# Kernel tuning notes

Hardware: AMD Instinct MI355X
Metric: run time of the kernel (lower is better)

The kernel has to match this reference:

```python
"""One inference step of a hybrid diffusion / flow-matching trunk (DEPTH layers, same weights for both groups).

Each layer (shared by context and latent tokens):
  adaLN modulation: (shift, scale, gate) x 2 = SiLU(cond) @ w_mod[l] + b_mod[l]; cond = c for latent
  tokens, c_ctx for context tokens.
  Sub-layer 1 (sandwich RMSNorm): h = RMSNorm(x)*(1+scale)+shift, ONE combined input projection whose
  columns are partitioned among three parallel head groups:
    - multi-head latent attention (8 heads): low-rank compressed q and kv, decoupled rotary key;
      2-D axial rotary on latent tokens (row = t // GRID_W, col = t % GRID_W), no position on context.
      Context queries see context keys; latent queries see [all context keys | all latent keys] in one softmax.
    - Fourier group (4 channel groups of 128): Re(2-D DFT over (positions, group channels)).
    - RWKV-7 group (8 heads of 64): bidirectional delta-rule state scan with data-dependent decay;
      latent scans start from the final context state of the same direction.
  outputs concatenated -> ONE output projection -> RMSNorm -> gate -> residual add.
  Sub-layer 2 (sandwich RMSNorm): gated MLP with a centred depthwise width-3 convolution over positions
  between the up-projection and the activation.

Inputs:
  x_prompt        (BATCH, SEQ, D_MODEL)          context tokens of group (i)
  x_sample        (DEC_BATCH, DEC_SEQ, D_MODEL)  noisy latent tokens of group (ii)
  cache_mla_ckv   (DEC_BATCH, DEPTH, PAST_LEN, KV_LORA)   normalised compressed context kv
  cache_mla_krope (DEC_BATCH, DEPTH, PAST_LEN, MLA_ROPE)  context decoupled keys (unrotated)
  state_rwkv      (DEC_BATCH, DEPTH, 2, RWKV_HEADS, RWKV_HEAD_DIM, RWKV_HEAD_DIM)
                  final context scan states [forward, backward], layout [value, key]
  c               (DEC_BATCH, D_MODEL)   conditioning vectors of group (ii)
  c_ctx           (D_MODEL,)             learned context modulation vector
  weights stacked over DEPTH (see setup_inputs).
Returns (y_prompt, y_sample, new_mla_ckv, new_mla_krope, new_rwkv_state):
  y_prompt        (BATCH, SEQ, D_MODEL)
  y_sample        (DEC_BATCH, DEC_SEQ, D_MODEL)
  new_mla_ckv     (BATCH, DEPTH, SEQ, KV_LORA)
  new_mla_krope   (BATCH, DEPTH, SEQ, MLA_ROPE)
  new_rwkv_state  (BATCH, DEPTH, 2, RWKV_HEADS, RWKV_HEAD_DIM, RWKV_HEAD_DIM)
"""
import math
import jax, jax.numpy as jnp
from jax import lax
import numpy as np

D_MODEL = 2048
BATCH = 16
SEQ = 256
DEPTH = 4
DEC_BATCH = 4
DEC_SEQ = 1024
PAST_LEN = 256

GRID_W = 64
MLA_HEADS = 8
MLA_NOPE = 128
MLA_ROPE = 64
MLA_V = 128
Q_LORA = 512
KV_LORA = 256
MLA_WIDTH = MLA_HEADS * MLA_V
FNET_GROUPS = 4
FNET_GROUP_DIM = 128
FNET_WIDTH = FNET_GROUPS * FNET_GROUP_DIM
RWKV_HEADS = 8
RWKV_HEAD_DIM = 64
RWKV_WIDTH = RWKV_HEADS * RWKV_HEAD_DIM
W_LORA = 64
A_LORA = 64
G_LORA = 128
MIX_WIDTH = MLA_WIDTH + FNET_WIDTH + RWKV_WIDTH
IN_SIZES = (Q_LORA, KV_LORA, MLA_ROPE, FNET_WIDTH, 3 * RWKV_WIDTH, W_LORA, A_LORA, G_LORA)
IN_WIDTH = Q_LORA + KV_LORA + MLA_ROPE + FNET_WIDTH + 3 * RWKV_WIDTH + W_LORA + A_LORA + G_LORA
D_FF = 5632
CONV_W = 3
QUERY_BLOCK = 128
ROPE_BASE = 10000.0
EPS = 1e-6
GN_EPS = 64e-5
DECAY_SCALE = math.exp(-0.5)


def _split(x, sizes):
    idx = np.cumsum(sizes)[:-1].tolist()
    return jnp.split(x, idx, axis=-1)


def rmsnorm(x, g):
    x32 = x.astype(jnp.float32)
    y = x32 * lax.rsqrt(jnp.mean(x32 * x32, axis=-1, keepdims=True) + EPS)
    return (y * g.astype(jnp.float32)).astype(x.dtype)


def dwconv3(x, w):
    xp = jnp.pad(x, ((0, 0), (1, 1), (0, 0)))
    return xp[:, :-2] * w[0] + xp[:, 1:-1] * w[1] + xp[:, 2:] * w[2]


def rope_tables(T, dtype):
    rows = T // GRID_W
    t = jnp.arange(rows * GRID_W)
    row = (t // GRID_W).astype(jnp.float32)
    col = (t % GRID_W).astype(jnp.float32)
    n = MLA_ROPE // 4
    inv = ROPE_BASE ** (-jnp.arange(n, dtype=jnp.float32) / n)
    ang = jnp.concatenate([row[:, None] * inv, col[:, None] * inv], axis=-1)
    return jnp.cos(ang).astype(dtype), jnp.sin(ang).astype(dtype)


def apply_rope(x, cos, sin):
    half = MLA_ROPE // 2
    x1, x2 = x[..., :half], x[..., half:]
    return jnp.concatenate([x1 * cos - x2 * sin, x1 * sin + x2 * cos], axis=-1)


def up_kv(c_kv, w_ukv):
    B, T, _ = c_kv.shape
    kv = (c_kv @ w_ukv).reshape(B, T, MLA_HEADS, MLA_NOPE + MLA_V)
    return kv[..., :MLA_NOPE], kv[..., MLA_NOPE:]


def block_attention(q_nope, q_rope, k_nope, k_rope, v):
    B, Tq, H, _ = q_nope.shape
    nb = Tq // QUERY_BLOCK
    scale = (MLA_NOPE + MLA_ROPE) ** -0.5

    def one_block(qs):
        qn, qr = qs
        s = jnp.einsum('bqhd,bkhd->bhqk', qn, k_nope) + jnp.einsum('bqhd,bkd->bhqk', qr, k_rope)
        p = jax.nn.softmax(s.astype(jnp.float32) * scale, axis=-1).astype(v.dtype)
        return jnp.einsum('bhqk,bkhd->bqhd', p, v)

    qn = q_nope.reshape(B, nb, QUERY_BLOCK, H, MLA_NOPE).swapaxes(0, 1)
    qr = q_rope.reshape(B, nb, QUERY_BLOCK, H, MLA_ROPE).swapaxes(0, 1)
    out = lax.map(one_block, (qn, qr))
    return out.swapaxes(0, 1).reshape(B, Tq, H * MLA_V)


def fourier_mix(xf):
    B, T, _ = xf.shape
    z = xf.astype(jnp.float32).reshape(B, T, FNET_GROUPS, FNET_GROUP_DIM)
    out = jnp.fft.fft2(z, axes=(1, 3), norm='ortho').real
    return out.reshape(B, T, FNET_WIDTH).astype(xf.dtype)


def rwkv_scan(r, w, kt, v, kh, a, s0):
    def step(S, inp):
        r_t, w_t, k_t, v_t, kh_t, a_t = inp
        sk = jnp.einsum('bhvk,bhk->bhv', S, kh_t)
        S = (S * w_t[:, :, None, :] - sk[..., None] * (a_t * kh_t)[:, :, None, :]
             + v_t[..., None] * k_t[:, :, None, :])
        return S, jnp.einsum('bhvk,bhk->bhv', S, r_t)

    xs = tuple(jnp.moveaxis(t, 1, 0) for t in (r, w, kt, v, kh, a))
    S, ys = lax.scan(step, s0, xs)
    return jnp.moveaxis(ys, 0, 1), S


def rwkv_mix(rkv, w_lo, a_lo, g_lo, p, s0_f, s0_b):
    B, T, _ = rkv.shape
    f32 = jnp.float32
    r, k, v = jnp.split(dwconv3(rkv, p['rwkv_conv']).astype(f32), 3, axis=-1)
    w_lo, a_lo, g_lo = w_lo.astype(f32), a_lo.astype(f32), g_lo.astype(f32)
    w = jnp.exp(-DECAY_SCALE * jax.nn.sigmoid(
        p['rwkv_w0'][:, None, None, :] + jnp.einsum('btr,drc->dbtc', jnp.tanh(w_lo), p['rwkv_w2'])))
    a = jax.nn.sigmoid(p['rwkv_a0'][:, None, None, :] + jnp.einsum('btr,drc->dbtc', a_lo, p['rwkv_a2']))
    g = jax.nn.sigmoid(g_lo) @ p['rwkv_g2']

    def heads(t):
        return t.reshape(t.shape[:-1] + (RWKV_HEADS, RWKV_HEAD_DIM))

    kappa = heads(k * p['rwkv_k_k'])
    kh = kappa * lax.rsqrt(jnp.sum(kappa * kappa, axis=-1, keepdims=True) + EPS)
    kt = heads(k * (1.0 + (a - 1.0) * p['rwkv_k_a']))
    rh, vh, wh, ah = heads(r), heads(v), heads(w), heads(a)
    y_f, S_f = rwkv_scan(rh, wh[0], kt[0], vh, kh, ah[0], s0_f.astype(f32))

    def flip(t):
        return t[:, ::-1]

    y_b, S_b = rwkv_scan(flip(rh), flip(wh[1]), flip(kt[1]), flip(vh), flip(kh), flip(ah[1]),
                         s0_b.astype(f32))
    y = y_f + flip(y_b)
    mu = jnp.mean(y, axis=-1, keepdims=True)
    var = jnp.mean((y - mu) ** 2, axis=-1, keepdims=True)
    yn = ((y - mu) * lax.rsqrt(var + GN_EPS)).reshape(B, T, RWKV_WIDTH) * p['rwkv_gn_g'] + p['rwkv_gn_b']
    bonus = jnp.sum(rh[None] * kt * heads(p['rwkv_r_k']), axis=-1, keepdims=True).sum(0) * vh
    out = (yn + bonus.reshape(B, T, RWKV_WIDTH)) * g
    return out.astype(rkv.dtype), S_f, S_b


def mixers(h, p, ctx, rope):
    B, T, _ = h.shape
    q_dn, kv_dn, k_rope, xf, rkv, w_lo, a_lo, g_lo = _split(h @ p['w_in'], IN_SIZES)
    q = (rmsnorm(q_dn, p['g_q_norm']) @ p['w_uq']).reshape(B, T, MLA_HEADS, MLA_NOPE + MLA_ROPE)
    q_nope, q_rope = q[..., :MLA_NOPE], q[..., MLA_NOPE:]
    c_kv = rmsnorm(kv_dn, p['g_kv_norm'])
    k_nope, v = up_kv(c_kv, p['w_ukv'])
    if ctx is None:
        k_nope_all, k_rope_all, v_all = k_nope, k_rope, v
        s0_f = jnp.zeros((B, RWKV_HEADS, RWKV_HEAD_DIM, RWKV_HEAD_DIM), jnp.float32)
        s0_b = s0_f
    else:
        ctx_ckv, ctx_krope, s0_f, s0_b = ctx
        cos, sin = rope
        q_rope = apply_rope(q_rope, cos[:, None], sin[:, None])
        k_rope_lat = apply_rope(k_rope, cos, sin)
        ck_nope, cv = up_kv(ctx_ckv.astype(h.dtype), p['w_ukv'])
        k_nope_all = jnp.concatenate([ck_nope, k_nope], axis=1)
        k_rope_all = jnp.concatenate([ctx_krope.astype(h.dtype), k_rope_lat], axis=1)
        v_all = jnp.concatenate([cv, v], axis=1)
    attn = block_attention(q_nope, q_rope, k_nope_all, k_rope_all, v_all)
    four = fourier_mix(xf)
    rw, S_f, S_b = rwkv_mix(rkv, w_lo, a_lo, g_lo, p, s0_f, s0_b)
    mix = jnp.concatenate([attn, four, rw], axis=-1)
    return mix, (c_kv, k_rope, S_f, S_b)


def conv_ffn(h, p):
    u = dwconv3(h @ p['ffn_w_up'], p['ffn_conv']) + p['ffn_conv_b']
    gate, val = jnp.split(u, 2, axis=-1)
    return (jax.nn.silu(gate) * val) @ p['ffn_w_down']


def trunk_layer(x, mod, p, ctx, rope):
    sh1, sc1, g1, sh2, sc2, g2 = jnp.split(mod[:, None, :].astype(x.dtype), 6, axis=-1)
    h = rmsnorm(x, p['g_pre_mix']) * (1.0 + sc1) + sh1
    mix, side = mixers(h, p, ctx, rope)
    x = x + g1 * rmsnorm(mix @ p['w_out'], p['g_post_mix'])
    h = rmsnorm(x, p['g_pre_ffn']) * (1.0 + sc2) + sh2
    x = x + g2 * rmsnorm(conv_ffn(h, p), p['g_post_ffn'])
    return x, side


def setup_inputs(seed: int = 0) -> dict:
    key = jax.random.key(seed)
    ks = jax.random.split(key, 40)

    def nrm(i, shape, scale):
        return jax.random.normal(ks[i], shape, jnp.float32) * scale

    L = DEPTH
    R = RWKV_WIDTH
    return {
        'x_prompt': nrm(0, (BATCH, SEQ, D_MODEL), 1.0),
        'x_sample': nrm(1, (DEC_BATCH, DEC_SEQ, D_MODEL), 1.0),
        'cache_mla_ckv': nrm(2, (DEC_BATCH, L, PAST_LEN, KV_LORA), 1.0),
        'cache_mla_krope': nrm(3, (DEC_BATCH, L, PAST_LEN, MLA_ROPE), 1.0),
        'state_rwkv': nrm(4, (DEC_BATCH, L, 2, RWKV_HEADS, RWKV_HEAD_DIM, RWKV_HEAD_DIM), 0.1),
        'c': nrm(5, (DEC_BATCH, D_MODEL), 1.0),
        'c_ctx': nrm(6, (D_MODEL,), 1.0),
        'w_mod': nrm(7, (L, D_MODEL, 6 * D_MODEL), 0.5 * D_MODEL ** -0.5),
        'b_mod': nrm(8, (L, 6 * D_MODEL), 0.01),
        'g_pre_mix': 1.0 + nrm(9, (L, D_MODEL), 0.05),
        'g_post_mix': 1.0 + nrm(10, (L, D_MODEL), 0.05),
        'g_pre_ffn': 1.0 + nrm(11, (L, D_MODEL), 0.05),
        'g_post_ffn': 1.0 + nrm(12, (L, D_MODEL), 0.05),
        'w_in': nrm(13, (L, D_MODEL, IN_WIDTH), D_MODEL ** -0.5),
        'g_q_norm': 1.0 + nrm(14, (L, Q_LORA), 0.05),
        'w_uq': nrm(15, (L, Q_LORA, MLA_HEADS * (MLA_NOPE + MLA_ROPE)), Q_LORA ** -0.5),
        'g_kv_norm': 1.0 + nrm(16, (L, KV_LORA), 0.05),
        'w_ukv': nrm(17, (L, KV_LORA, MLA_HEADS * (MLA_NOPE + MLA_V)), KV_LORA ** -0.5),
        'rwkv_conv': nrm(18, (L, CONV_W, 3 * R), CONV_W ** -0.5),
        'rwkv_w0': nrm(19, (L, 2, R), 1.0),
        'rwkv_w2': nrm(20, (L, 2, W_LORA, R), 0.5 * W_LORA ** -0.5),
        'rwkv_a0': nrm(21, (L, 2, R), 0.5),
        'rwkv_a2': nrm(22, (L, 2, A_LORA, R), 0.5 * A_LORA ** -0.5),
        'rwkv_g2': nrm(23, (L, G_LORA, R), G_LORA ** -0.5),
        'rwkv_k_k': 0.85 + nrm(24, (L, R), 0.05),
        'rwkv_k_a': 1.0 + nrm(25, (L, R), 0.05),
        'rwkv_r_k': nrm(26, (L, R), 0.1),
        'rwkv_gn_g': 1.0 + nrm(27, (L, R), 0.05),
        'rwkv_gn_b': nrm(28, (L, R), 0.01),
        'w_out': nrm(29, (L, MIX_WIDTH, D_MODEL), MIX_WIDTH ** -0.5),
        'ffn_w_up': nrm(30, (L, D_MODEL, 2 * D_FF), D_MODEL ** -0.5),
        'ffn_conv': nrm(31, (L, CONV_W, 2 * D_FF), CONV_W ** -0.5),
        'ffn_conv_b': nrm(32, (L, 2 * D_FF), 0.01),
        'ffn_w_down': nrm(33, (L, D_FF, D_MODEL), D_FF ** -0.5),
    }


def reference(x_prompt, x_sample, cache_mla_ckv, cache_mla_krope, state_rwkv, c, c_ctx,
              w_mod, b_mod, g_pre_mix, g_post_mix, g_pre_ffn, g_post_ffn,
              w_in, g_q_norm, w_uq, g_kv_norm, w_ukv,
              rwkv_conv, rwkv_w0, rwkv_w2, rwkv_a0, rwkv_a2, rwkv_g2,
              rwkv_k_k, rwkv_k_a, rwkv_r_k, rwkv_gn_g, rwkv_gn_b,
              w_out, ffn_w_up, ffn_conv, ffn_conv_b, ffn_w_down):
    rope = rope_tables(x_sample.shape[1], x_sample.dtype)
    xp, xs = x_prompt, x_sample
    ckv_out, krope_out, state_out = [], [], []
    for l in range(DEPTH):
        p = {
            'g_pre_mix': g_pre_mix[l], 'g_post_mix': g_post_mix[l],
            'g_pre_ffn': g_pre_ffn[l], 'g_post_ffn': g_post_ffn[l],
            'w_in': w_in[l], 'g_q_norm': g_q_norm[l], 'w_uq': w_uq[l],
            'g_kv_norm': g_kv_norm[l], 'w_ukv': w_ukv[l],
            'rwkv_conv': rwkv_conv[l], 'rwkv_w0': rwkv_w0[l], 'rwkv_w2': rwkv_w2[l],
            'rwkv_a0': rwkv_a0[l], 'rwkv_a2': rwkv_a2[l], 'rwkv_g2': rwkv_g2[l],
            'rwkv_k_k': rwkv_k_k[l], 'rwkv_k_a': rwkv_k_a[l], 'rwkv_r_k': rwkv_r_k[l],
            'rwkv_gn_g': rwkv_gn_g[l], 'rwkv_gn_b': rwkv_gn_b[l],
            'w_out': w_out[l], 'ffn_w_up': ffn_w_up[l], 'ffn_conv': ffn_conv[l],
            'ffn_conv_b': ffn_conv_b[l], 'ffn_w_down': ffn_w_down[l],
        }
        mod_ctx = jax.nn.silu(c_ctx)[None, :] @ w_mod[l] + b_mod[l]
        mod_lat = jax.nn.silu(c) @ w_mod[l] + b_mod[l]
        xp, (ckv, kr, s_f, s_b) = trunk_layer(xp, mod_ctx, p, None, None)
        ckv_out.append(ckv)
        krope_out.append(kr)
        state_out.append(jnp.stack([s_f, s_b], axis=1))
        ctx = (cache_mla_ckv[:, l], cache_mla_krope[:, l], state_rwkv[:, l, 0], state_rwkv[:, l, 1])
        xs, _ = trunk_layer(xs, mod_lat, p, ctx, rope)
    new_mla_ckv = jnp.stack(ckv_out, axis=1)
    new_mla_krope = jnp.stack(krope_out, axis=1)
    new_rwkv_state = jnp.stack(state_out, axis=1)
    return (xp, xs, new_mla_ckv, new_mla_krope, new_rwkv_state)
```

## Files before the change

### kernel.hip

```cpp
#include <hip/hip_runtime.h>
#include <cstdio>
#include <cstdint>
namespace pg8 {
#define PG8_LAS __attribute__((address_space(3)))
typedef unsigned short bf16_t;
typedef short bf16x8 __attribute__((ext_vector_type(8)));
typedef float f32x4 __attribute__((ext_vector_type(4)));
typedef unsigned u32x4 __attribute__((ext_vector_type(4)));
constexpr int BM = 256, BK = 64, HALF = 128, HTB = HALF * BK * 2  , STAGE_BYTES = 8 * HTB, NXCD = 8, WGM = 8;

__host__ __device__ __forceinline__ int lds_byte(int r, int c) { const int st = (r >> 4) * 2 + (c >> 5), rr = r & 15, cc = c & 31, ob = rr * 64 + cc * 2; return st * 1024 + (ob ^ (((ob >> 9) & 1) << 5)); }
__host__ __device__ __forceinline__ void stage_rc(int b, int& R, int& C) { const int st = b / 1024, sb = b % 1024, swz = sb ^ (((sb >> 9) & 1) << 5); R = (st >> 1) * 16 + swz / 64; C = (st & 1) * 32 + (swz % 64) / 2; }
__host__ __device__ __forceinline__ int perm32(int rho) { const int n = rho >> 4, i = rho & 15; return 8 * (i >> 2) + 4 * n + (i & 3); }

struct Unit { int pm, pn; };
struct Gemm { const bf16_t* A; const bf16_t* Bt; int M, N, K; };

struct StaticOrder {
    int nM, nN, nwg, G, c;
    __host__ __device__ void init(int M, int N, int G_, int c_) { nM = M / BM; nN = N / BM; nwg = nM * nN; G = G_; c = c_; }
    __host__ __device__ bool next(int i, Unit& u) const {
        const long L = (long)i * G + c; if (L >= nwg) return false;
        int wgid = (int)L; { const int q = nwg / NXCD, r = nwg % NXCD, xcd = wgid % NXCD, off = wgid / NXCD; wgid = (xcd < r ? xcd * (q + 1) : r * (q + 1) + (xcd - r) * q) + off; }
        const int nig = WGM * nN, gid = wgid / nig, fm = gid * WGM, gsz = (nM - fm) < WGM ? (nM - fm) : WGM;
        u.pm = fm + ((wgid % nig) % gsz); u.pn = (wgid % nig) / gsz; return true;
    }
    __device__ __forceinline__ void a_ready(const Unit&) const {}
    __device__ __forceinline__ void done(const Unit&) const {}
};

__device__ __forceinline__ unsigned cvt_pk_bf16(float lo, float hi) { unsigned r; asm volatile("v_cvt_pk_bf16_f32 %0, %1, %2" : "=v"(r) : "v"(lo), "v"(hi)); return r; }
typedef float f32x2 __attribute__((ext_vector_type(2)));
struct EpiF32 {
    static constexpr bool PERM = false, AFTER_DRAIN = false;
    float* C; int ldc; const float* bias;
    __device__ __forceinline__ void operator()(const f32x4 (&acc)[2][2][4][2], const Unit& u, int wr, int wc, int fr, int fq) const {
        const int row0 = u.pm * BM + wr * 64 + fr, col0 = u.pn * BM + wc * 32 + 4 * fq;
        f32x4 bv[2][2];
#pragma unroll
        for (int bj = 0; bj < 2; ++bj)
#pragma unroll
            for (int n = 0; n < 2; ++n) bv[bj][n] = bias ? *(const f32x4*)(bias + col0 + bj * HALF + n * 16) : (f32x4){0.f, 0.f, 0.f, 0.f};
#pragma unroll
        for (int ai = 0; ai < 2; ++ai)
#pragma unroll
            for (int m = 0; m < 4; ++m) { float* rowp = C + (size_t)(row0 + ai * HALF + m * 16) * ldc + col0;
#pragma unroll
                for (int bj = 0; bj < 2; ++bj)
#pragma unroll
                    for (int n = 0; n < 2; ++n) *(f32x4*)(rowp + bj * HALF + n * 16) = acc[ai][bj][m][n] + bv[bj][n]; }
    }
};
struct EpiAny {
    static constexpr bool PERM = true, AFTER_DRAIN = false;
    void* O; int ldc; int f32;
    __device__ __forceinline__ void operator()(const f32x4 (&acc)[2][2][4][2], const Unit& u, int wr, int wc, int fr, int fq) const {
        const int row0 = u.pm * BM + wr * 64 + fr, col0 = u.pn * BM + wc * 32 + 8 * fq;
        if (f32) {
#pragma unroll
            for (int ai = 0; ai < 2; ++ai)
#pragma unroll
                for (int m = 0; m < 4; ++m) { float* rowp = (float*)O + (size_t)(row0 + ai * HALF + m * 16) * ldc + col0;
#pragma unroll
                    for (int bj = 0; bj < 2; ++bj) { *(f32x4*)(rowp + bj * HALF) = acc[ai][bj][m][0]; *(f32x4*)(rowp + bj * HALF + 4) = acc[ai][bj][m][1]; } }
        } else {
#pragma unroll
            for (int ai = 0; ai < 2; ++ai)
#pragma unroll
                for (int m = 0; m < 4; ++m) { bf16_t* rowp = (bf16_t*)O + (size_t)(row0 + ai * HALF + m * 16) * ldc + col0;
#pragma unroll
                    for (int bj = 0; bj < 2; ++bj) { const f32x4 v0 = acc[ai][bj][m][0], v1 = acc[ai][bj][m][1];
                        u32x4 w; w.x = cvt_pk_bf16(v0[0], v0[1]); w.y = cvt_pk_bf16(v0[2], v0[3]); w.z = cvt_pk_bf16(v1[0], v1[1]); w.w = cvt_pk_bf16(v1[2], v1[3]);
                        *(u32x4*)(rowp + bj * HALF) = w; } }
        }
    }
};
template <class Epi, class Sched, bool ALIGN_EPI = false, bool SP2 = false>
__device__ __forceinline__ void gemm_phase(PG8_LAS unsigned char* lds, const Gemm g, const Sched& S, const Epi& E) {
    int tid_ = threadIdx.x; asm volatile("" : "+v"(tid_));
    const int tid = tid_, wid = __builtin_amdgcn_readfirstlane(tid >> 6), lane = tid & 63, wr = wid >> 2, wc = wid & 3, fr = lane & 15, fq = lane >> 4;
    const int K = g.K, nt = K / BK;
    unsigned voffA[2], voffB[2];
#pragma unroll
    for (int i = 0; i < 2; ++i) { int R, C; stage_rc(tid * 16 + i * 8192, R, C); const int Rb = Epi::PERM ? ((R & ~31) + perm32(R & 31)) : R;
        voffA[i] = (unsigned)(R * K + C) * 2u; voffB[i] = (unsigned)(Rb * K + C) * 2u; }
    const size_t kstep = (size_t)(BK * 2);
    const size_t hstep = (size_t)HALF * K * 2;
    const size_t tstep = 2 * hstep;
    const unsigned ldsw = (unsigned)wid * 1024u;
    const int aoff = lds_byte(wr * 64 + fr, fq * 8), boff = lds_byte(wc * 32 + fr, fq * 8);
#define PG8_SA(b, h) (((b) * 2 + (h)) * HTB)
#define PG8_SB(b, h) ((4 + (b) * 2 + (h)) * HTB)
#define PG8_STAGE(bufoff, gbase, voff) do { _Pragma("unroll") for (int _i = 0; _i < 2; ++_i) \
        __builtin_amdgcn_global_load_lds((const unsigned*)((const char*)(gbase) + (voff)[_i]), (PG8_LAS unsigned*)(lds + (bufoff) + ldsw + _i * 8192), 16, 0, 0); } while (0)
#define PG8_LDA(dst, b, h) do { _Pragma("unroll") for (int m = 0; m < 4; ++m) _Pragma("unroll") for (int k = 0; k < 2; ++k) dst[m][k] = *(const PG8_LAS bf16x8*)(lds + PG8_SA(b, h) + aoff + m * 2048 + k * 1024); } while (0)
#define PG8_LDB(dst, b, h) do { _Pragma("unroll") for (int n = 0; n < 2; ++n) _Pragma("unroll") for (int k = 0; k < 2; ++k) dst[n][k] = *(const PG8_LAS bf16x8*)(lds + PG8_SB(b, h) + boff + n * 2048 + k * 1024); } while (0)
#define PG8_MMA(ai, bj, At, Bt) do { __builtin_amdgcn_s_setprio(1); _Pragma("unroll") for (int m = 0; m < 4; ++m) _Pragma("unroll") for (int n = 0; n < 2; ++n) _Pragma("unroll") for (int k = 0; k < 2; ++k) \
        acc[ai][bj][m][n] = __builtin_amdgcn_mfma_f32_16x16x32_bf16(Bt[n][k], At[m][k], acc[ai][bj][m][n], 0, 0, 0); __builtin_amdgcn_s_setprio(0); } while (0)
#define PG8_WAIT_V(n) asm volatile("s_waitcnt vmcnt(" #n ")" ::: "memory")
#define PG8_WAIT_L(n) asm volatile("s_waitcnt lgkmcnt(" #n ")" ::: "memory")
#define PG8_BAR __builtin_amdgcn_s_barrier()
#define PG8_SCHED __builtin_amdgcn_sched_barrier(0)
    Unit cur, nxt; int ui = 0;
    if (!S.next(0, cur)) return;
    f32x4 acc[2][2][4][2];
#pragma unroll
    for (int a = 0; a < 2; ++a)
#pragma unroll
        for (int b = 0; b < 2; ++b)
#pragma unroll
            for (int m = 0; m < 4; ++m)
#pragma unroll
                for (int n = 0; n < 2; ++n) acc[a][b][m][n] = (f32x4){0.f, 0.f, 0.f, 0.f};
    bf16x8 At[4][2], B0[2][2], B1[2][2];
    const char* cA = (const char*)g.A + (size_t)cur.pm * tstep; const char* cB = (const char*)g.Bt + (size_t)cur.pn * tstep;
    S.a_ready(cur);
    if constexpr (SP2) {
        PG8_STAGE(PG8_SB(0, 0), cB, voffB); PG8_STAGE(PG8_SB(0, 1), cB + hstep, voffB); PG8_STAGE(PG8_SA(0, 0), cA, voffA); PG8_STAGE(PG8_SA(0, 1), cA + hstep, voffA);
        if (wr == 1) PG8_BAR;
        PG8_WAIT_V(2); PG8_BAR;
        PG8_STAGE(PG8_SB(1, 0), cB + kstep, voffB); PG8_STAGE(PG8_SA(1, 0), cA + kstep, voffA); PG8_STAGE(PG8_SB(1, 1), cB + hstep + kstep, voffB);
        PG8_WAIT_V(6); PG8_BAR;
    } else {
        PG8_STAGE(PG8_SB(0, 0), cB, voffB); PG8_STAGE(PG8_SA(0, 0), cA, voffA); PG8_STAGE(PG8_SB(0, 1), cB + hstep, voffB); PG8_STAGE(PG8_SA(0, 1), cA + hstep, voffA);
        if (wr == 1) PG8_BAR;
        PG8_WAIT_V(4); PG8_BAR;
        PG8_STAGE(PG8_SB(1, 0), cB + kstep, voffB); PG8_STAGE(PG8_SA(1, 0), cA + kstep, voffA); PG8_STAGE(PG8_SB(1, 1), cB + hstep + kstep, voffB);
        PG8_WAIT_V(6); PG8_BAR;
    }
    for (;;) {
        const bool has_next = S.next(ui + 1, nxt);
        const char* nA = has_next ? (const char*)g.A + (size_t)nxt.pm * tstep : cA; const char* nB = has_next ? (const char*)g.Bt + (size_t)nxt.pn * tstep : cB;
        for (int t = 0; t < nt; t += 2) {
            const bool last = (t == nt - 2);
            const char* a1 = cA + (size_t)(t + 1) * kstep;
            const char* a2 = last ? nA : cA + (size_t)(t + 2) * kstep; const char* b2 = last ? nB : cB + (size_t)(t + 2) * kstep;
            const char* a3 = a2 + kstep; const char* b3 = b2 + kstep;
            if (last && has_next) S.a_ready(nxt);
            if constexpr (SP2) {
            PG8_LDB(B0, 0, 0); PG8_LDB(B1, 0, 1); PG8_SCHED; PG8_LDA(At, 0, 0); PG8_STAGE(PG8_SA(1, 1), a1 + hstep, voffA);
            PG8_WAIT_V(8); PG8_WAIT_L(0); PG8_BAR; PG8_MMA(0, 0, At, B0); PG8_MMA(0, 1, At, B1); PG8_BAR; PG8_SCHED;
            PG8_LDA(At, 0, 1); PG8_STAGE(PG8_SB(0, 0), b2, voffB); PG8_STAGE(PG8_SB(0, 1), b2 + hstep, voffB); PG8_STAGE(PG8_SA(0, 0), a2, voffA);
            PG8_WAIT_V(8); PG8_WAIT_L(0); PG8_BAR; PG8_MMA(1, 0, At, B0); PG8_MMA(1, 1, At, B1); PG8_BAR; PG8_SCHED;
            PG8_LDB(B0, 1, 0); PG8_LDB(B1, 1, 1); PG8_SCHED; PG8_LDA(At, 1, 0); PG8_STAGE(PG8_SA(0, 1), a2 + hstep, voffA);
            PG8_WAIT_V(8); PG8_WAIT_L(0); PG8_BAR; PG8_MMA(0, 0, At, B0); PG8_MMA(0, 1, At, B1); PG8_BAR; PG8_SCHED;
            PG8_LDA(At, 1, 1); PG8_STAGE(PG8_SB(1, 0), b3, voffB); PG8_STAGE(PG8_SB(1, 1), b3 + hstep, voffB); PG8_STAGE(PG8_SA(1, 0), a3, voffA);
            PG8_WAIT_V(8); PG8_WAIT_L(0); PG8_BAR; PG8_MMA(1, 0, At, B0); PG8_MMA(1, 1, At, B1); PG8_BAR; PG8_SCHED;
            } else {
            PG8_LDB(B0, 0, 0); PG8_SCHED; PG8_LDA(At, 0, 0); PG8_STAGE(PG8_SA(1, 1), a1 + hstep, voffA);
            PG8_WAIT_L(8); PG8_BAR; PG8_WAIT_L(0); PG8_MMA(0, 0, At, B0); PG8_BAR; PG8_SCHED;
            PG8_LDB(B1, 0, 1); PG8_STAGE(PG8_SB(0, 0), b2, voffB);
            PG8_BAR; PG8_WAIT_L(0); PG8_MMA(0, 1, At, B1); PG8_BAR;
            PG8_LDA(At, 0, 1); PG8_STAGE(PG8_SA(0, 0), a2, voffA);
            PG8_BAR; PG8_WAIT_L(0); PG8_MMA(1, 0, At, B0); PG8_BAR; PG8_SCHED;
            PG8_STAGE(PG8_SB(0, 1), b2 + hstep, voffB);
            PG8_WAIT_V(6); PG8_BAR; PG8_MMA(1, 1, At, B1); PG8_BAR;
            PG8_LDB(B0, 1, 0); PG8_SCHED; PG8_LDA(At, 1, 0); PG8_STAGE(PG8_SA(0, 1), a2 + hstep, voffA);
            PG8_WAIT_L(8); PG8_BAR; PG8_WAIT_L(0); PG8_MMA(0, 0, At, B0); PG8_BAR; PG8_SCHED;
            PG8_LDB(B1, 1, 1); PG8_STAGE(PG8_SB(1, 0), b3, voffB);
            PG8_BAR; PG8_WAIT_L(0); PG8_MMA(0, 1, At, B1); PG8_BAR;
            PG8_LDA(At, 1, 1); PG8_STAGE(PG8_SA(1, 0), a3, voffA);
            PG8_BAR; PG8_WAIT_L(0); PG8_MMA(1, 0, At, B0); PG8_BAR; PG8_SCHED;
            PG8_STAGE(PG8_SB(1, 1), b3 + hstep, voffB);
            PG8_WAIT_V(6); PG8_BAR; PG8_MMA(1, 1, At, B1); PG8_BAR;
            }
        }
        if constexpr (ALIGN_EPI) { if (wr == 0) PG8_BAR; }
        if constexpr (!Epi::AFTER_DRAIN) { E(acc, cur, wr, wc, fr, fq); S.done(cur); }
        if (!has_next) break;
#pragma unroll
        for (int a = 0; a < 2; ++a)
#pragma unroll
            for (int b = 0; b < 2; ++b)
#pragma unroll
                for (int m = 0; m < 4; ++m)
#pragma unroll
                    for (int n = 0; n < 2; ++n) acc[a][b][m][n] = (f32x4){0.f, 0.f, 0.f, 0.f};
        cur = nxt; cA = nA; cB = nB; ++ui;
        if constexpr (ALIGN_EPI) { if (wr == 1) PG8_BAR; }
    }
    PG8_WAIT_V(0);
    if constexpr (!ALIGN_EPI) { if (wr == 0) PG8_BAR; }
    PG8_BAR;
    if constexpr (Epi::AFTER_DRAIN) { E.fused(acc, cur, wr, wc, fr, fq, lds, wid, lane); S.done(cur); }
#undef PG8_SA
#undef PG8_SB
#undef PG8_STAGE
#undef PG8_LDA
#undef PG8_LDB
#undef PG8_MMA
#undef PG8_WAIT_V
#undef PG8_WAIT_L
#undef PG8_BAR
#undef PG8_SCHED
}
}

constexpr int DM = 2048, NTOK = 8192, NCTX = 4096, DEPTH = 4, NIN = 34;
constexpr int INW = 3136, INP = 3328;
constexpr int OFF_KV = 512, OFF_KR = 768, OFF_XF = 832, OFF_RKV = 1344, OFF_WLO = 2880, OFF_ALO = 2944, OFF_GLO = 3008;
constexpr int DFF = 5632, UPN = 11264, KVROWS = 9216, LORAN = 2560, QW = 1536;
constexpr float EPS = 1e-6f, GN_EPS = 64e-5f, DECAY_SCALE = 0.6065306597126334f;
enum { I_XP = 0, I_XS, I_CKV, I_CKR, I_ST, I_C, I_CCTX, I_WMOD, I_BMOD, I_GPREMIX, I_GPOSTMIX, I_GPREFFN, I_GPOSTFFN, I_WIN, I_GQ, I_WUQ, I_GKV, I_WUKV,
       I_RCONV, I_RW0, I_RW2, I_RA0, I_RA2, I_RG2, I_RKK, I_RKA, I_RRK, I_GNG, I_GNB, I_WOUT, I_WUP, I_FCONV, I_FCONVB, I_WDOWN };
constexpr size_t OUT_X = 0, OUT_CKV = (size_t)NTOK * DM, OUT_KR = OUT_CKV + (size_t)16 * 4 * 256 * 256, OUT_ST = OUT_KR + (size_t)16 * 4 * 256 * 64, OUT_END = OUT_ST + (size_t)16 * 4 * 2 * 8 * 64 * 64;

constexpr size_t A256(size_t x) { return (x + 255) & ~(size_t)255; }
constexpr size_t WS_CTL = 0, CTL_BYTES = 1u << 20;
constexpr size_t WS_MOD   = WS_CTL + CTL_BYTES;
constexpr size_t WS_ROPE  = WS_MOD + A256((size_t)4 * 5 * 12288 * 4);
constexpr size_t WS_P256  = WS_ROPE + A256((size_t)2 * 1024 * 32 * 4);
constexpr size_t WS_P1024 = WS_P256 + A256((size_t)256 * 512 * 2);
constexpr size_t WS_MBD   = WS_P1024 + A256((size_t)1024 * 2048 * 2);
constexpr size_t WS_WL    = WS_MBD + A256((size_t)1024 * 512 * 2);
constexpr size_t WS_WIN   = WS_WL + A256((size_t)4 * LORAN * 256 * 2);
constexpr size_t WS_WUQ   = WS_WIN + A256((size_t)4 * INP * DM * 2);
constexpr size_t WS_WUKV  = WS_WUQ + A256((size_t)4 * QW * 512 * 2);
constexpr size_t WS_WOUT  = WS_WUKV + A256((size_t)4 * 2048 * 256 * 2);
constexpr size_t WS_WUP   = WS_WOUT + A256((size_t)4 * DM * DM * 2);
constexpr size_t WS_WDN   = WS_WUP + A256((size_t)4 * UPN * DM * 2);
constexpr size_t WS_H     = WS_WDN + A256((size_t)4 * DM * DFF * 2);
constexpr size_t WS_PROJ  = WS_H + A256((size_t)NTOK * DM * 2);
constexpr size_t WS_QN    = WS_PROJ + A256((size_t)NTOK * INP * 4);
constexpr size_t WS_CKVA  = WS_QN + A256((size_t)NTOK * 512 * 2);
constexpr size_t WS_KR    = WS_CKVA + A256((size_t)KVROWS * 256 * 2);
constexpr size_t WS_XF    = WS_KR + A256((size_t)KVROWS * 64 * 2);
constexpr size_t WS_AL    = WS_XF + A256((size_t)NTOK * 512 * 2);
constexpr size_t WS_RC    = WS_AL + A256((size_t)NTOK * 256 * 2);
constexpr size_t WS_KC    = WS_RC + A256((size_t)NTOK * 512 * 4);
constexpr size_t WS_VC    = WS_KC + A256((size_t)NTOK * 512 * 4);
constexpr size_t WS_NK    = WS_VC + A256((size_t)NTOK * 512 * 4);
constexpr size_t WS_Q     = WS_NK + A256((size_t)NTOK * 8 * 4);
constexpr size_t WS_KV    = WS_Q + A256((size_t)NTOK * QW * 2);
constexpr size_t WS_LORA  = WS_KV + A256((size_t)KVROWS * 2048 * 2);
constexpr size_t WS_Y     = WS_LORA + A256((size_t)NTOK * LORAN * 4);
constexpr size_t WS_YF    = WS_Y + A256((size_t)NTOK * 1024 * 2);
constexpr size_t WS_YB    = WS_YF + A256((size_t)NTOK * 512 * 4);
constexpr size_t WS_BON   = WS_YB + A256((size_t)NTOK * 512 * 4);
constexpr size_t WS_MIX   = WS_BON + A256((size_t)2 * NTOK * 8 * 4);
constexpr size_t WS_O     = WS_MIX + A256((size_t)NTOK * DM * 2);
constexpr size_t WS_U     = WS_O + A256((size_t)NTOK * DM * 4);
constexpr size_t WS_ACT   = WS_U + A256((size_t)NTOK * UPN * 2);
constexpr size_t WS_END   = WS_ACT + A256((size_t)NTOK * DFF * 2);
constexpr int CW_TMO = 0, CW_CODE = 1, CW_QUEUE = 64  , CW_BAR = 4096;
constexpr int NPHASES = 2 + 11 * DEPTH;
constexpr int RING_OFF = 0, RING_BYTES = 131072, LDSCTL_OFF = RING_BYTES, MISC_OFF = LDSCTL_OFF + 320, LDS_BYTES = 147456, NWAVES = 8;

#define GAS __attribute__((address_space(1)))
#define LAS __attribute__((address_space(3)))
typedef unsigned short bf16;
typedef unsigned v4u __attribute__((ext_vector_type(4)));
typedef unsigned v2u __attribute__((ext_vector_type(2)));
typedef float f32x4 __attribute__((ext_vector_type(4)));
typedef float f32x2 __attribute__((ext_vector_type(2)));
typedef float f32x16 __attribute__((ext_vector_type(16)));
typedef short bf16x8 __attribute__((ext_vector_type(8)));
typedef short s16x4 __attribute__((ext_vector_type(4)));
typedef GAS unsigned gu32;
#define RLX_AGENT __ATOMIC_RELAXED, __HIP_MEMORY_SCOPE_AGENT
#define LDS_WAIT() asm volatile("s_waitcnt lgkmcnt(0)" ::: "memory")
#define VM_WAIT() asm volatile("s_waitcnt vmcnt(0)" ::: "memory")
#define SBAR() __builtin_amdgcn_sched_barrier(0)
__device__ __forceinline__ unsigned cvtpk(float lo, float hi) { unsigned r; asm volatile("v_cvt_pk_bf16_f32 %0, %1, %2" : "=v"(r) : "v"(lo), "v"(hi)); return r; }
__device__ __forceinline__ bf16 f2bf(float f) { return (bf16)(cvtpk(f, 0.f) & 0xffffu); }
__device__ __forceinline__ float bf2f(short s) { return __uint_as_float(((unsigned)(unsigned short)s) << 16); }
__device__ __forceinline__ float wave_sum(float v) {
#pragma unroll
    for (int o = 1; o < 64; o <<= 1) v += __shfl_xor(v, o);
    return v;
}
template <int CTRL> __device__ __forceinline__ float dpp_mov(float x) { return __int_as_float(__builtin_amdgcn_update_dpp(0, __float_as_int(x), CTRL, 0xf, 0xf, true)); }
__device__ __forceinline__ float allred16(float x) {
    x += dpp_mov<0xB1>(x);
    x += dpp_mov<0x4E>(x);
    x += dpp_mov<0x141>(x);
    x += dpp_mov<0x140>(x);
    return x;
}
__device__ __forceinline__ float sigmoidf_(float x) { return 1.0f / (1.0f + __expf(-x)); }
#define XB_TMO      128
#define XB_XCNT(j)  (256  + 64 * (j))
#define XB_XSUB(j)  (1280 + 64 * (j))
#define XB_XGEN(j)  (2304 + 64 * (j))
#define XB_TOP      3328
#define XB_TOPGEN   3392
#define XCD_BAR_WORDS 3456
#define XB_SPIN_CAP (1u << 18)

__device__ __forceinline__ unsigned xb_ld(unsigned* p)              { return __hip_atomic_load(p, __ATOMIC_RELAXED, __HIP_MEMORY_SCOPE_AGENT); }
__device__ __forceinline__ unsigned xb_add(unsigned* p, unsigned v) { return __hip_atomic_fetch_add(p, v, __ATOMIC_RELAXED, __HIP_MEMORY_SCOPE_AGENT); }
__device__ __forceinline__ unsigned xb_xcc_id() { return (unsigned)__builtin_amdgcn_s_getreg((3 << 11) | 20) & 0xFu; }
#define XB_SPIN(cond, bar) do { unsigned _sp = 0; while (cond) { __builtin_amdgcn_s_sleep(1); \
    if ((++_sp & 255u) == 0u) { if (xb_ld(&(bar)[XB_TMO])) break; if (_sp > XB_SPIN_CAP) { atomicAdd(&(bar)[XB_TMO], 1u); break; } } } } while (0)

struct XcdBarrier {
    unsigned* bar; unsigned x;
    volatile LAS unsigned* st;
};

__device__ __forceinline__ XcdBarrier xcd_barrier_post(unsigned* bar, volatile LAS unsigned* st) {
    XcdBarrier b; b.bar = bar; b.x = xb_xcc_id(); b.st = st;
    if (threadIdx.x == 0) (void)xb_add(&bar[XB_XCNT(b.x)], 1u);
    return b;
}
__device__ __forceinline__ void xcd_barrier_complete(unsigned* bar, unsigned x, unsigned& nloc, unsigned& nx) {
    const unsigned G = gridDim.x * gridDim.y * gridDim.z;
    unsigned sum, cnt, mine, sp = 0u;
    for (;;) {
        sum = 0u; cnt = 0u; mine = 0u;
#pragma unroll
        for (unsigned j = 0; j < 16; ++j) { const unsigned c = xb_ld(&bar[XB_XCNT(j)]); sum += c; cnt += (c > 0u) ? 1u : 0u; mine = (j == x) ? c : mine; }
        if (sum == G) break;
        __builtin_amdgcn_s_sleep(1);
        if ((++sp & 255u) == 0u) { if (xb_ld(&bar[XB_TMO])) break; if (sp > XB_SPIN_CAP) { atomicAdd(&bar[XB_TMO], 1u); break; } }
    }
    nloc = mine > 0u ? mine : 1u; nx = cnt > 0u ? cnt : 1u;
}

__device__ __forceinline__ void xcd_barrier(const XcdBarrier& b) {
    asm volatile("s_waitcnt vmcnt(0)" ::: "memory");
    __syncthreads();
    if (threadIdx.x == 0) {
        unsigned* bar = b.bar;
        __builtin_amdgcn_s_waitcnt(0);
        unsigned nloc = b.st[0], nx = b.st[1];
        if (nloc == 0u) { xcd_barrier_complete(bar, b.x, nloc, nx); b.st[0] = nloc; b.st[1] = nx; }
        const unsigned old = xb_add(&bar[XB_XSUB(b.x)], 1u);
        const unsigned gen = old / nloc;
        if (old + 1u == (gen + 1u) * nloc) {
            __builtin_amdgcn_fence(__ATOMIC_RELEASE, "agent");
            asm volatile("s_waitcnt vmcnt(0)" ::: "memory");
            const unsigned og = xb_add(&bar[XB_TOP], 1u);
            const unsigned tg = og / nx;
            if (og + 1u == (tg + 1u) * nx) xb_add(&bar[XB_TOPGEN], 1u);
            else XB_SPIN(xb_ld(&bar[XB_TOPGEN]) == tg, bar);
            __builtin_amdgcn_fence(__ATOMIC_ACQUIRE, "agent");
            xb_add(&bar[XB_XGEN(b.x)], 1u);
            asm volatile("s_waitcnt vmcnt(0)" ::: "memory");
        } else {
            XB_SPIN(xb_ld(&bar[XB_XGEN(b.x)]) == gen, bar);
            __builtin_amdgcn_fence(__ATOMIC_ACQUIRE, "agent");
            asm volatile("s_waitcnt vmcnt(0)" ::: "memory");
        }
    }
    __syncthreads();
}

struct Frame {
    LAS unsigned char* lds;
    volatile LAS unsigned* MISC;
    gu32* ctl;
    int tid, lane, wave, vcu, G;
    const float* const* in;
    float* out; unsigned char* ws;
};
#define WSP(T, off) ((T*)(F.ws + (off)))

__device__ __forceinline__ void p0_transpose_item(const float* W, int K, int N, bf16* WT, LAS float* scr, int item, int lane) {
    const int nblk = N / 32, kb = item / nblk, nb = item % nblk, k0 = 64 * kb, n0 = 32 * nb;
#pragma unroll 8
    for (int i = 0; i < 32; ++i) { const int kk = 2 * i + (lane >> 5); scr[kk * 33 + (lane & 31)] = W[(size_t)(k0 + kk) * N + n0 + (lane & 31)]; }
    LDS_WAIT(); asm volatile("" ::: "memory");
    const int c = lane & 7;
#pragma unroll
    for (int j = 0; j < 4; ++j) { const int n = (lane >> 3) + 8 * j; const LAS float* s = scr + (8 * c) * 33 + n;
        v4u o; o.x = cvtpk(s[0 * 33], s[1 * 33]); o.y = cvtpk(s[2 * 33], s[3 * 33]); o.z = cvtpk(s[4 * 33], s[5 * 33]); o.w = cvtpk(s[6 * 33], s[7 * 33]);
        *(GAS v4u*)(WT + (size_t)(n0 + n) * K + k0 + 8 * c) = o; }
    LDS_WAIT(); asm volatile("" ::: "memory");
}
__device__ __forceinline__ void p0_prologue(Frame& F) {
    LAS float* scr = (LAS float*)(F.lds + RING_OFF + F.wave * 16384);
    const int gw = F.vcu * NWAVES + F.wave, NGW = F.G * NWAVES;
    constexpr int I_IN = (DM / 64) * (INW / 32), I_UQ = (512 / 64) * (QW / 32), I_UKV = (256 / 64) * (2048 / 32), I_OUT = (DM / 64) * (DM / 32), I_UP = (DM / 64) * (UPN / 32), I_DN = (DFF / 64) * (DM / 32);
    constexpr int I_LAYER = I_IN + I_UQ + I_UKV + I_OUT + I_UP + I_DN;
    for (int it = gw; it < DEPTH * I_LAYER; it += NGW) {
        const int l = it / I_LAYER; int r = it % I_LAYER;
        if (r < I_IN) { p0_transpose_item(F.in[I_WIN] + (size_t)l * DM * INW, DM, INW, WSP(bf16, WS_WIN) + (size_t)l * INP * DM, scr, r, F.lane); continue; } r -= I_IN;
        if (r < I_UQ) { p0_transpose_item(F.in[I_WUQ] + (size_t)l * 512 * QW, 512, QW, WSP(bf16, WS_WUQ) + (size_t)l * QW * 512, scr, r, F.lane); continue; } r -= I_UQ;
        if (r < I_UKV) { p0_transpose_item(F.in[I_WUKV] + (size_t)l * 256 * 2048, 256, 2048, WSP(bf16, WS_WUKV) + (size_t)l * 2048 * 256, scr, r, F.lane); continue; } r -= I_UKV;
        if (r < I_OUT) { p0_transpose_item(F.in[I_WOUT] + (size_t)l * DM * DM, DM, DM, WSP(bf16, WS_WOUT) + (size_t)l * DM * DM, scr, r, F.lane); continue; } r -= I_OUT;
        if (r < I_UP) { p0_transpose_item(F.in[I_WUP] + (size_t)l * DM * UPN, DM, UPN, WSP(bf16, WS_WUP) + (size_t)l * UPN * DM, scr, r, F.lane); continue; } r -= I_UP;
        p0_transpose_item(F.in[I_WDOWN] + (size_t)l * DFF * DM, DFF, DM, WSP(bf16, WS_WDN) + (size_t)l * DM * DFF, scr, r, F.lane);
    }
    const long gt = (long)F.vcu * 512 + F.tid, NGT = (long)F.G * 512;
    for (long i = gt; i < (long)DEPTH * (INP - INW) * DM / 8; i += NGT) { const int l = (int)(i / ((INP - INW) * DM / 8)); const long r = i % ((INP - INW) * DM / 8);
        *(v4u*)(WSP(bf16, WS_WIN) + (size_t)l * INP * DM + (size_t)INW * DM + r * 8) = (v4u){0u, 0u, 0u, 0u}; }
    for (long i = gt; i < (long)DEPTH * LORAN * 256; i += NGT) { const int l = (int)(i / (LORAN * 256)), n = (int)((i / 256) % LORAN), k = (int)(i & 255);
        float v = 0.f;
        if (n < 1024) { if (k < 64) v = F.in[I_RW2][(((size_t)l * 2 + (n >> 9)) * 64 + k) * 512 + (n & 511)]; }
        else if (n < 2048) { if (k >= 64 && k < 128) v = F.in[I_RA2][(((size_t)l * 2 + ((n - 1024) >> 9)) * 64 + (k - 64)) * 512 + (n & 511)]; }
        else { if (k >= 128) v = F.in[I_RG2][((size_t)l * 128 + (k - 128)) * 512 + (n - 2048)]; }
        WSP(bf16, WS_WL)[i] = f2bf(v); }
    for (long i = gt; i < 1024 * 512; i += NGT) { const int n = (int)(i >> 9), k = (int)(i & 511), g = n >> 8, j = n & 255, g2 = k >> 7, c = k & 127;
        float v = 0.f; if (g == g2) { const int m = (c * (j & 127)) & 127; v = (j < 128) ? cospif((float)m * (1.0f / 64.0f)) : sinpif((float)m * (1.0f / 64.0f)); }
        WSP(bf16, WS_MBD)[i] = f2bf(v); }
    for (long i = gt; i < 256 * 512; i += NGT) { const int tp = (int)(i >> 9), t = (int)(i & 511), m = (tp * (t & 255)) & 255; const float sc = 0.005524271728019903f;
        const float v = (t < 256) ? cospif((float)m * (1.0f / 128.0f)) : -sinpif((float)m * (1.0f / 128.0f)); WSP(bf16, WS_P256)[i] = f2bf(v * sc); }
    for (long i = gt; i < 1024 * 2048; i += NGT) { const int tp = (int)(i >> 11), t = (int)(i & 2047), m = (tp * (t & 1023)) & 1023; const float sc = 0.0027621358640099515f;
        const float v = (t < 1024) ? cospif((float)m * (1.0f / 512.0f)) : -sinpif((float)m * (1.0f / 512.0f)); WSP(bf16, WS_P1024)[i] = f2bf(v * sc); }
    for (long i = gt; i < 1024 * 32; i += NGT) { const int t = (int)(i >> 5), ii = (int)(i & 31); const float pos = (ii < 16) ? (float)(t >> 6) : (float)(t & 63);
        const float inv = exp2f(-(float)(ii & 15) * (13.287712379549449f / 16.0f)); const float ang = pos * inv;
        WSP(float, WS_ROPE)[i] = cosf(ang); WSP(float, WS_ROPE)[1024 * 32 + i] = sinf(ang); }
    {
        LAS float* sc = (LAS float*)(F.lds);
        LAS float* red = (LAS float*)(F.lds + 40960);
        bool have = false;
        for (int it = F.vcu; it < DEPTH * 96; it += F.G) {
            if (!have) { __syncthreads();
                for (int i = F.tid; i < 5 * 2048; i += 512) { const int cd = i >> 11, k = i & 2047; const float x = (cd == 0) ? F.in[I_CCTX][k] : F.in[I_C][(cd - 1) * 2048 + k]; sc[i] = x * sigmoidf_(x); }
                __syncthreads(); have = true; }
            const int l = it / 96, ch = it % 96, kh = F.lane >> 5, c4 = F.lane & 31;
            const float* wp = F.in[I_WMOD] + (size_t)l * DM * 12288 + (size_t)ch * 128 + 4 * c4;
            f32x4 a0 = {0.f, 0.f, 0.f, 0.f}, a1 = a0, a2 = a0, a3 = a0, a4 = a0;
#pragma unroll 8
            for (int i = 0; i < 128; ++i) { const int k = 256 * F.wave + 2 * i + kh; const f32x4 wv = *(const f32x4*)(wp + (size_t)k * 12288);
                a0 += wv * sc[k]; a1 += wv * sc[2048 + k]; a2 += wv * sc[4096 + k]; a3 += wv * sc[6144 + k]; a4 += wv * sc[8192 + k]; }
            const int part = F.wave * 2 + kh;
            *(LAS f32x4*)(red + (part * 5 + 0) * 128 + 4 * c4) = a0; *(LAS f32x4*)(red + (part * 5 + 1) * 128 + 4 * c4) = a1; *(LAS f32x4*)(red + (part * 5 + 2) * 128 + 4 * c4) = a2;
            *(LAS f32x4*)(red + (part * 5 + 3) * 128 + 4 * c4) = a3; *(LAS f32x4*)(red + (part * 5 + 4) * 128 + 4 * c4) = a4;
            __syncthreads();
            for (int i = F.tid; i < 640; i += 512) { const int cd = i >> 7, col = i & 127; float s = F.in[I_BMOD][(size_t)l * 12288 + ch * 128 + col];
#pragma unroll
                for (int p = 0; p < 16; ++p) s += red[(p * 5 + cd) * 128 + col];
                WSP(float, WS_MOD)[((size_t)l * 5 + cd) * 12288 + ch * 128 + col] = s; }
            __syncthreads();
        }
    }
}

template <int MODE> __device__ __forceinline__ void norm_phase(Frame& F, int l) {
    LAS float* vA = (LAS float*)(F.lds); LAS float* vB = vA + 2048; LAS float* vC = vB + 2048;
    const float* MOD = WSP(float, WS_MOD);
    const bool doh = (MODE != 2) || (l < DEPTH - 1);
    for (int ch = F.vcu; ch < NTOK / 32; ch += F.G) {
        const int row0 = 32 * ch, cond = row0 < NCTX ? 0 : 1 + ((row0 - NCTX) >> 10);
        __syncthreads();
        { const int col = 4 * F.tid;
          if (MODE != 0) { const float* gate = MOD + ((size_t)l * 5 + cond) * 12288 + (MODE == 1 ? 4096 : 10240) + col; const float* gp = F.in[MODE == 1 ? I_GPOSTMIX : I_GPOSTFFN] + (size_t)l * DM + col;
              *(LAS f32x4*)(vA + col) = *(const f32x4*)gate * *(const f32x4*)gp; }
          if (doh) { const int ln = (MODE == 2) ? l + 1 : l; const float* mb = MOD + ((size_t)ln * 5 + cond) * 12288;
              const float* gpre = F.in[MODE == 1 ? I_GPREFFN : I_GPREMIX] + (size_t)ln * DM + col;
              const float* scp = mb + (MODE == 1 ? 8192 : 2048) + col; const float* shp = mb + (MODE == 1 ? 6144 : 0) + col;
              *(LAS f32x4*)(vB + col) = *(const f32x4*)gpre * (*(const f32x4*)scp + 1.0f); *(LAS f32x4*)(vC + col) = *(const f32x4*)shp; } }
        __syncthreads();
        for (int rr = 0; rr < 4; ++rr) {
            const int row = row0 + 4 * F.wave + rr;
            float* xrow = F.out + OUT_X + (size_t)row * DM;
            f32x4 x[8];
            if (MODE == 0) { const float* src = row < NCTX ? F.in[I_XP] + (size_t)row * DM : F.in[I_XS] + (size_t)(row - NCTX) * DM;
#pragma unroll
                for (int j = 0; j < 8; ++j) x[j] = *(const f32x4*)(src + 4 * F.lane + 256 * j); }
            else { const float* orow = WSP(float, WS_O) + (size_t)row * DM; f32x4 o[8]; float ss = 0.f;
#pragma unroll
                for (int j = 0; j < 8; ++j) { o[j] = *(const f32x4*)(orow + 4 * F.lane + 256 * j); x[j] = *(const f32x4*)(xrow + 4 * F.lane + 256 * j); ss += o[j].x * o[j].x + o[j].y * o[j].y + o[j].z * o[j].z + o[j].w * o[j].w; }
                const float rs = rsqrtf(wave_sum(ss) * (1.0f / DM) + EPS);
#pragma unroll
                for (int j = 0; j < 8; ++j) x[j] += *(const LAS f32x4*)(vA + 4 * F.lane + 256 * j) * (o[j] * rs); }
#pragma unroll
            for (int j = 0; j < 8; ++j) *(f32x4*)(xrow + 4 * F.lane + 256 * j) = x[j];
            if (doh) { float ss = 0.f;
#pragma unroll
                for (int j = 0; j < 8; ++j) ss += x[j].x * x[j].x + x[j].y * x[j].y + x[j].z * x[j].z + x[j].w * x[j].w;
                const float rs = rsqrtf(wave_sum(ss) * (1.0f / DM) + EPS);
                bf16* hrow = WSP(bf16, WS_H) + (size_t)row * DM;
#pragma unroll
                for (int j = 0; j < 8; ++j) { const f32x4 hv = (x[j] * rs) * *(const LAS f32x4*)(vB + 4 * F.lane + 256 * j) + *(const LAS f32x4*)(vC + 4 * F.lane + 256 * j);
                    v2u w; w.x = cvtpk(hv.x, hv.y); w.y = cvtpk(hv.z, hv.w); *(v2u*)(hrow + 4 * F.lane + 256 * j) = w; } }
        }
    }
}

__device__ __forceinline__ int kv_row(int row) { return row < NCTX ? row : NCTX + ((row - NCTX) >> 10) * 1280 + 256 + ((row - NCTX) & 1023); }
__device__ __forceinline__ void prep_phase(Frame& F, int l) {
    const int gw = F.vcu * NWAVES + F.wave, NGW = F.G * NWAVES, lane = F.lane;
    const float* PROJ = WSP(float, WS_PROJ);
    for (int row = gw; row < NTOK; row += NGW) {
        const float* pr = PROJ + (size_t)row * INP;
        const int kvr = kv_row(row);
        { f32x4 q0 = *(const f32x4*)(pr + 4 * lane), q1 = *(const f32x4*)(pr + 256 + 4 * lane);
          float ss = q0.x * q0.x + q0.y * q0.y + q0.z * q0.z + q0.w * q0.w + q1.x * q1.x + q1.y * q1.y + q1.z * q1.z + q1.w * q1.w;
          const float rs = rsqrtf(wave_sum(ss) * (1.0f / 512.0f) + EPS);
          const float* g = F.in[I_GQ] + (size_t)l * 512;
          q0 = q0 * rs * *(const f32x4*)(g + 4 * lane); q1 = q1 * rs * *(const f32x4*)(g + 256 + 4 * lane);
          bf16* qn = WSP(bf16, WS_QN) + (size_t)row * 512;
          v2u w; w.x = cvtpk(q0.x, q0.y); w.y = cvtpk(q0.z, q0.w); *(v2u*)(qn + 4 * lane) = w; w.x = cvtpk(q1.x, q1.y); w.y = cvtpk(q1.z, q1.w); *(v2u*)(qn + 256 + 4 * lane) = w; }
        { f32x4 kv = *(const f32x4*)(pr + OFF_KV + 4 * lane);
          const float rs = rsqrtf(wave_sum(kv.x * kv.x + kv.y * kv.y + kv.z * kv.z + kv.w * kv.w) * (1.0f / 256.0f) + EPS);
          kv = kv * rs * *(const f32x4*)(F.in[I_GKV] + (size_t)l * 256 + 4 * lane);
          v2u w; w.x = cvtpk(kv.x, kv.y); w.y = cvtpk(kv.z, kv.w); *(v2u*)(WSP(bf16, WS_CKVA) + (size_t)kvr * 256 + 4 * lane) = w;
          if (row < NCTX) *(f32x4*)(F.out + OUT_CKV + ((size_t)((row >> 8) * DEPTH + l) * 256 + (row & 255)) * 256 + 4 * lane) = kv; }
        { const float kr = pr[OFF_KR + lane]; float val = kr;
          if (row < NCTX) F.out[OUT_KR + ((size_t)((row >> 8) * DEPTH + l) * 256 + (row & 255)) * 64 + lane] = kr;
          else { const int t = (row - NCTX) & 1023, i = lane & 31; const float c = WSP(float, WS_ROPE)[t * 32 + i], s = WSP(float, WS_ROPE)[1024 * 32 + t * 32 + i];
              const float other = __shfl_xor(kr, 32); val = (lane < 32) ? kr * c - other * s : other * s + kr * c; }
          WSP(bf16, WS_KR)[(size_t)kvr * 64 + lane] = f2bf(val); }
        { bf16* xf = WSP(bf16, WS_XF) + (size_t)row * 512;
#pragma unroll
          for (int j = 0; j < 2; ++j) { const f32x4 v = *(const f32x4*)(pr + OFF_XF + 4 * lane + 256 * j); v2u w; w.x = cvtpk(v.x, v.y); w.y = cvtpk(v.z, v.w); *(v2u*)(xf + 4 * lane + 256 * j) = w; } }
        { bf16* al = WSP(bf16, WS_AL) + (size_t)row * 256;
          al[lane] = f2bf(tanhf(pr[OFF_WLO + lane])); al[64 + lane] = f2bf(pr[OFF_ALO + lane]);
          const f32x2 g = *(const f32x2*)(pr + OFF_GLO + 2 * lane); *(unsigned*)(al + 128 + 2 * lane) = cvtpk(sigmoidf_(g.x), sigmoidf_(g.y)); }
    }
    for (int it = gw; it < (NTOK / 32) * 24; it += NGW) {
        const int chunk = it / 24, grp = it % 24, row0 = 32 * chunk, which = grp >> 3, hh = grp & 7;
        const int s0 = row0 < NCTX ? (row0 & ~255) : NCTX + ((row0 - NCTX) & ~1023), send = s0 + (row0 < NCTX ? 256 : 1024);
        const int ch = 64 * grp + lane, cc = 64 * hh + lane;
        const float* cw = F.in[I_RCONV] + (size_t)l * 3 * 1536;
        const float w0 = cw[ch], w1 = cw[1536 + ch], w2 = cw[3072 + ch];
        const float kk = F.in[I_RKK][(size_t)l * 512 + cc];
        float* dst = WSP(float, which == 0 ? WS_RC : (which == 1 ? WS_KC : WS_VC));
        const float* src = PROJ + OFF_RKV + ch;
        float prev = row0 > s0 ? src[(size_t)(row0 - 1) * INP] : 0.f, cur = src[(size_t)row0 * INP];
#pragma unroll 4
        for (int i = 0; i < 32; ++i) { const int row = row0 + i; const float nxt = (row + 1 < send) ? src[(size_t)(row + 1) * INP] : 0.f;
            const float o = prev * w0 + cur * w1 + nxt * w2; dst[(size_t)row * 512 + cc] = o;
            if (which == 1) { const float kap = o * kk; const float ss = wave_sum(kap * kap); if (lane == 0) WSP(float, WS_NK)[row * 8 + hh] = rsqrtf(ss + EPS); }
            prev = cur; cur = nxt; }
    }
    { const long gt = (long)F.vcu * 512 + F.tid, NGT = (long)F.G * 512;
      for (long i = gt; i < 1024 * 64; i += NGT) { const int r = (int)(i >> 6), c4 = (int)(i & 63) * 4, b = r >> 8, j = r & 255;
          const f32x4 v = *(const f32x4*)(F.in[I_CKV] + (((size_t)b * DEPTH + l) * 256 + j) * 256 + c4); v2u w; w.x = cvtpk(v.x, v.y); w.y = cvtpk(v.z, v.w);
          *(v2u*)(WSP(bf16, WS_CKVA) + (size_t)(NCTX + b * 1280 + j) * 256 + c4) = w; }
      for (long i = gt; i < 1024 * 16; i += NGT) { const int r = (int)(i >> 4), c4 = (int)(i & 15) * 4, b = r >> 8, j = r & 255;
          const f32x4 v = *(const f32x4*)(F.in[I_CKR] + (((size_t)b * DEPTH + l) * 256 + j) * 64 + c4); v2u w; w.x = cvtpk(v.x, v.y); w.y = cvtpk(v.z, v.w);
          *(v2u*)(WSP(bf16, WS_KR) + (size_t)(NCTX + b * 1280 + j) * 64 + c4) = w; } }
}

__device__ __forceinline__ void post_phase(Frame& F, int l) {
    const int gw = F.vcu * NWAVES + F.wave, NGW = F.G * NWAVES, lane = F.lane;
    for (int row = gw; row < NTOK; row += NGW) {
#pragma unroll
        for (int h = 0; h < 8; ++h) { const int c = 64 * h + lane;
            const float y = WSP(float, WS_YF)[(size_t)row * 512 + c] + WSP(float, WS_YB)[(size_t)row * 512 + c];
            const float mu = wave_sum(y) * (1.0f / 64.0f); const float d = y - mu; const float var = wave_sum(d * d) * (1.0f / 64.0f);
            const float yn = d * rsqrtf(var + GN_EPS) * F.in[I_GNG][(size_t)l * 512 + c] + F.in[I_GNB][(size_t)l * 512 + c];
            const float bonus = WSP(float, WS_BON)[(size_t)row * 8 + h] + WSP(float, WS_BON)[(size_t)NTOK * 8 + (size_t)row * 8 + h];
            const float o = (yn + bonus * WSP(float, WS_VC)[(size_t)row * 512 + c]) * WSP(float, WS_LORA)[(size_t)row * LORAN + 2048 + c];
            WSP(bf16, WS_MIX)[(size_t)row * DM + 1536 + c] = f2bf(o); }
    }
}

__device__ __forceinline__ void ffn_act_phase(Frame& F, int l) {
    const int gw = F.vcu * NWAVES + F.wave, NGW = F.G * NWAVES, lane = F.lane;
    const bf16* U = WSP(bf16, WS_U);
    for (int it = gw; it < (NTOK / 32) * 11; it += NGW) {
        const int chunk = it / 11, slab = it % 11, row0 = 32 * chunk, col = 512 * slab + 8 * lane;
        const int s0 = row0 < NCTX ? (row0 & ~255) : NCTX + ((row0 - NCTX) & ~1023), send = s0 + (row0 < NCTX ? 256 : 1024);
        const float* cw = F.in[I_FCONV] + (size_t)l * 3 * UPN; const float* cb = F.in[I_FCONVB] + (size_t)l * UPN;
        float wg[3][8], wv[3][8], bg[8], bv[8];
#pragma unroll
        for (int j = 0; j < 3; ++j)
#pragma unroll
            for (int e = 0; e < 8; ++e) { wg[j][e] = cw[(size_t)j * UPN + col + e]; wv[j][e] = cw[(size_t)j * UPN + DFF + col + e]; }
#pragma unroll
        for (int e = 0; e < 8; ++e) { bg[e] = cb[col + e]; bv[e] = cb[DFF + col + e]; }
        const bf16x8 z8 = {0, 0, 0, 0, 0, 0, 0, 0};
        bf16x8 pg = row0 > s0 ? *(const bf16x8*)(U + (size_t)(row0 - 1) * UPN + col) : z8, pv = row0 > s0 ? *(const bf16x8*)(U + (size_t)(row0 - 1) * UPN + DFF + col) : z8;
        bf16x8 cg = *(const bf16x8*)(U + (size_t)row0 * UPN + col), cv = *(const bf16x8*)(U + (size_t)row0 * UPN + DFF + col);
#pragma unroll 2
        for (int i = 0; i < 32; ++i) { const int row = row0 + i; const bool hn = row + 1 < send;
            const bf16x8 ng = hn ? *(const bf16x8*)(U + (size_t)(row + 1) * UPN + col) : z8, nv = hn ? *(const bf16x8*)(U + (size_t)(row + 1) * UPN + DFF + col) : z8;
            float r[8];
#pragma unroll
            for (int e = 0; e < 8; ++e) { const float g = bf2f(pg[e]) * wg[0][e] + bf2f(cg[e]) * wg[1][e] + bf2f(ng[e]) * wg[2][e] + bg[e];
                const float v = bf2f(pv[e]) * wv[0][e] + bf2f(cv[e]) * wv[1][e] + bf2f(nv[e]) * wv[2][e] + bv[e]; r[e] = g * sigmoidf_(g) * v; }
            v4u w; w.x = cvtpk(r[0], r[1]); w.y = cvtpk(r[2], r[3]); w.z = cvtpk(r[4], r[5]); w.w = cvtpk(r[6], r[7]);
            *(v4u*)(WSP(bf16, WS_ACT) + (size_t)row * DFF + col) = w;
            pg = cg; pv = cv; cg = ng; cv = nv; }
    }
}

__device__ __forceinline__ void scan_unit(Frame& F, int l, int s, int h, int d) {
    const int tid = F.tid, lane = F.lane, wv = F.wave;
    const int T = s < 16 ? 256 : 1024, row0 = s < 16 ? 256 * s : NCTX + 1024 * (s - 16), NCH = T / 32;
    LAS float* SV = (LAS float*)F.lds;
    LAS float* YS = (LAS float*)(F.lds + 98304);
    const int rp = lane >> 4, kq = lane & 15, rowA = 8 * wv + 2 * rp;
    f32x4 st0 = {0.f, 0.f, 0.f, 0.f}, st1 = st0;
    if (s >= 16) { const float* sp = F.in[I_ST] + ((((size_t)(s - 16) * DEPTH + l) * 2 + d) * 8 + h) * 4096 + rowA * 64 + 4 * kq; st0 = *(const f32x4*)sp; st1 = *(const f32x4*)(sp + 64); }
    const int si = tid >> 4, sn = (tid & 15) * 4, cbase = 64 * h + sn;
    const f32x4 w0v = *(const f32x4*)(F.in[I_RW0] + ((size_t)l * 2 + d) * 512 + cbase), a0v = *(const f32x4*)(F.in[I_RA0] + ((size_t)l * 2 + d) * 512 + cbase);
    const f32x4 kkv = *(const f32x4*)(F.in[I_RKK] + (size_t)l * 512 + cbase), kav = *(const f32x4*)(F.in[I_RKA] + (size_t)l * 512 + cbase), rkv = *(const f32x4*)(F.in[I_RRK] + (size_t)l * 512 + cbase);
    float* Yout = WSP(float, d == 0 ? WS_YF : WS_YB); float* BON = WSP(float, WS_BON) + (size_t)d * NTOK * 8;
    const float* RC = WSP(float, WS_RC); const float* KC = WSP(float, WS_KC); const float* VC = WSP(float, WS_VC); const float* NK = WSP(float, WS_NK); const float* LORA = WSP(float, WS_LORA);
    f32x4 gr, gk, gv, gwp, gap; float gnk;
#define SCAN_ROW(c) (row0 + (d == 0 ? 32 * (c) + si : T - 1 - (32 * (c) + si)))
#define SCAN_LOADG(c) do { const size_t row_ = (size_t)SCAN_ROW(c); gr = *(const f32x4*)(RC + row_ * 512 + cbase); gk = *(const f32x4*)(KC + row_ * 512 + cbase); gv = *(const f32x4*)(VC + row_ * 512 + cbase); \
        gwp = *(const f32x4*)(LORA + row_ * LORAN + d * 512 + cbase); gap = *(const f32x4*)(LORA + row_ * LORAN + 1024 + d * 512 + cbase); gnk = NK[row_ * 8 + h]; } while (0)
#define SCAN_WRITES(buf, c) do { const f32x4 kh_ = gk * kkv * gnk; f32x4 w_, a_; \
        _Pragma("unroll") for (int e = 0; e < 4; ++e) { w_[e] = __expf(-DECAY_SCALE * sigmoidf_(w0v[e] + gwp[e])); a_[e] = sigmoidf_(a0v[e] + gap[e]); } \
        const f32x4 b_ = a_ * kh_, kt_ = gk * ((a_ - 1.0f) * kav + 1.0f); const f32x4 bb_ = gr * rkv * kt_; \
        const float bon_ = allred16((bb_.x + bb_.y) + (bb_.z + bb_.w)); if ((tid & 15) == 0) BON[(size_t)SCAN_ROW(c) * 8 + h] = bon_; \
        LAS float* p_ = SV + (buf) * 12288 + si * 384 + sn; *(LAS f32x4*)(p_) = w_; *(LAS f32x4*)(p_ + 64) = kh_; *(LAS f32x4*)(p_ + 128) = b_; *(LAS f32x4*)(p_ + 192) = kt_; \
        *(LAS f32x4*)(p_ + 256) = gr; *(LAS f32x4*)(p_ + 320) = gv; } while (0)
    SCAN_LOADG(0); SCAN_WRITES(0, 0); __syncthreads();
    for (int c = 0; c < NCH; ++c) {
        if (c + 1 < NCH) SCAN_LOADG(c + 1);
        const LAS float* sv = SV + (c & 1) * 12288; LAS float* ys = YS + (c & 1) * 2048;
        f32x4 w4 = *(const LAS f32x4*)(sv + 4 * kq), kh4 = *(const LAS f32x4*)(sv + 64 + 4 * kq), b4 = *(const LAS f32x4*)(sv + 128 + 4 * kq), kt4 = *(const LAS f32x4*)(sv + 192 + 4 * kq), r4 = *(const LAS f32x4*)(sv + 256 + 4 * kq);
        f32x2 v2 = *(const LAS f32x2*)(sv + 320 + rowA);
#pragma unroll 4
        for (int i = 0; i < 32; ++i) {
            const LAS float* pn = sv + ((i + 1) & 31) * 384;
            const f32x4 nw = *(const LAS f32x4*)(pn + 4 * kq), nkh = *(const LAS f32x4*)(pn + 64 + 4 * kq), nb = *(const LAS f32x4*)(pn + 128 + 4 * kq), nkt = *(const LAS f32x4*)(pn + 192 + 4 * kq), nr = *(const LAS f32x4*)(pn + 256 + 4 * kq);
            const f32x2 nv = *(const LAS f32x2*)(pn + 320 + rowA);
            float sk0 = (st0.x * kh4.x + st0.y * kh4.y) + (st0.z * kh4.z + st0.w * kh4.w), sk1 = (st1.x * kh4.x + st1.y * kh4.y) + (st1.z * kh4.z + st1.w * kh4.w);
            sk0 = allred16(sk0); sk1 = allred16(sk1);
            st0 = st0 * w4 - b4 * sk0 + kt4 * v2.x; st1 = st1 * w4 - b4 * sk1 + kt4 * v2.y;
            float y0 = (st0.x * r4.x + st0.y * r4.y) + (st0.z * r4.z + st0.w * r4.w), y1 = (st1.x * r4.x + st1.y * r4.y) + (st1.z * r4.z + st1.w * r4.w);
            y0 = allred16(y0); y1 = allred16(y1);
            if (kq == 0) *(LAS f32x2*)(ys + i * 64 + rowA) = (f32x2){y0, y1};
            w4 = nw; kh4 = nkh; b4 = nb; kt4 = nkt; r4 = nr; v2 = nv;
        }
        if (c + 1 < NCH) SCAN_WRITES((c + 1) & 1, c + 1);
        __syncthreads();
        *(f32x4*)(Yout + (size_t)SCAN_ROW(c) * 512 + cbase) = *(const LAS f32x4*)(ys + si * 64 + sn);
    }
    if (s < 16) { float* op = F.out + OUT_ST + ((((size_t)s * DEPTH + l) * 2 + d) * 8 + h) * 4096 + rowA * 64 + 4 * kq; *(f32x4*)op = st0; *(f32x4*)(op + 64) = st1; }
#undef SCAN_ROW
#undef SCAN_LOADG
#undef SCAN_WRITES
}

constexpr float ATT_SCALE = 0.07216878364870322f;
constexpr float ATT_THR = 8.f;
#define KSWZ(row, colB) ((row) * 256 + ((colB) ^ (((row) & 7) << 4)))
__device__ __forceinline__ int crow(int r, int hi) { return (r & 3) + 8 * (r >> 2) + 4 * hi; }
__device__ __forceinline__ void partialSM(f32x16& p0, f32x16& p1, float& m_reg, float& mn, float& alpha) {
    constexpr float C = ATT_SCALE * 1.4426950408889634f;
    float pmax = p0[0];
#pragma unroll
    for (int r = 1; r < 16; ++r) pmax = fmaxf(pmax, p0[r]);
#pragma unroll
    for (int r = 0; r < 16; ++r) pmax = fmaxf(pmax, p1[r]);
    { auto rr = __builtin_amdgcn_permlane32_swap(__float_as_uint(pmax), __float_as_uint(pmax), false, false); pmax = fmaxf(__uint_as_float(rr[0]), __uint_as_float(rr[1])); }
    if (__builtin_expect(__all(pmax - m_reg <= ATT_THR / ATT_SCALE), 1)) { mn = m_reg; alpha = 1.f; }
    else { mn = fmaxf(m_reg, pmax); alpha = __builtin_amdgcn_exp2f((m_reg - mn) * C); m_reg = mn; }
    const float mnC = -mn * C;
#pragma unroll
    for (int r = 0; r < 16; ++r) p0[r] = __builtin_amdgcn_exp2f(fmaf(p0[r], C, mnC));
#pragma unroll
    for (int r = 0; r < 16; ++r) p1[r] = __builtin_amdgcn_exp2f(fmaf(p1[r], C, mnC));
}
__device__ __forceinline__ void finishSM(f32x16& p0, f32x16& p1, float alpha, float& l_reg, bf16x8& pa0, bf16x8& pa1, bf16x8& pa2, bf16x8& pa3) {
    float ps = 0;
#pragma unroll
    for (int r = 0; r < 16; ++r) ps += p0[r];
#pragma unroll
    for (int r = 0; r < 16; ++r) ps += p1[r];
    { auto rr = __builtin_amdgcn_permlane32_swap(__float_as_uint(ps), __float_as_uint(ps), false, false); ps = __uint_as_float(rr[0]) + __uint_as_float(rr[1]); }
    l_reg = l_reg * alpha + ps;
#define PK4(P, BASE, OUT) do { unsigned a0 = cvtpk(P[BASE + 0], P[BASE + 1]), a1 = cvtpk(P[BASE + 2], P[BASE + 3]);   \
    unsigned b0 = cvtpk(P[BASE + 4], P[BASE + 5]), b1 = cvtpk(P[BASE + 6], P[BASE + 7]);                              \
    auto r0 = __builtin_amdgcn_permlane32_swap(a0, b0, false, false); auto r1 = __builtin_amdgcn_permlane32_swap(a1, b1, false, false); \
    v4u w = {r0[0], r1[0], r0[1], r1[1]}; OUT = *reinterpret_cast<bf16x8*>(&w); } while (0)
    PK4(p0, 0, pa0); PK4(p0, 8, pa1); PK4(p1, 0, pa2); PK4(p1, 8, pa3);
#undef PK4
}
__device__ __forceinline__ int v_st(int k, int c) { const int kk = (k & ~0xC) | ((k & 4) << 1) | ((k & 8) >> 1); return ((kk >> 3) * 4 + (c >> 5)) * 512 + ((kk & 7) * 32 + (c & 31)) * 2; }
__device__ __forceinline__ int v_rd_base(int lane) { return ((lane & 3) << 3) | (((lane >> 2) & 3) << 6) | (((lane >> 4) & 1) << 5) | (((lane >> 5) & 1) << 8); }
constexpr int v_rd_off(int d0, int ks, int half) { return d0 * 512 + ks * 4096 + half * 2048; }
template <int OFF> __device__ __forceinline__ s16x4 tr_read(int vb) { s16x4 r; asm volatile("ds_read_b64_tr_b16 %0, %1 offset:%2" : "=&v"(r) : "v"(vb), "i"(OFF) : "memory"); return r; }
template <int D0> __device__ __forceinline__ void pv_one(f32x16& od, int vb, bf16x8 pa0, bf16x8 pa1, bf16x8 pa2, bf16x8 pa3) {
    const s16x4 l0 = tr_read<v_rd_off(D0, 0, 0)>(vb), h0 = tr_read<v_rd_off(D0, 0, 1)>(vb), l1 = tr_read<v_rd_off(D0, 1, 0)>(vb), h1 = tr_read<v_rd_off(D0, 1, 1)>(vb);
    const s16x4 l2 = tr_read<v_rd_off(D0, 2, 0)>(vb), h2 = tr_read<v_rd_off(D0, 2, 1)>(vb), l3 = tr_read<v_rd_off(D0, 3, 0)>(vb), h3 = tr_read<v_rd_off(D0, 3, 1)>(vb);
    asm volatile("s_waitcnt lgkmcnt(0)" ::: "memory"); SBAR();
#define PK(L, H) (bf16x8){L[0], L[1], L[2], L[3], H[0], H[1], H[2], H[3]}
    od = __builtin_amdgcn_mfma_f32_32x32x16_bf16(pa0, PK(l0, h0), od, 0, 0, 0);
    od = __builtin_amdgcn_mfma_f32_32x32x16_bf16(pa1, PK(l1, h1), od, 0, 0, 0);
    od = __builtin_amdgcn_mfma_f32_32x32x16_bf16(pa2, PK(l2, h2), od, 0, 0, 0);
    od = __builtin_amdgcn_mfma_f32_32x32x16_bf16(pa3, PK(l3, h3), od, 0, 0, 0);
#undef PK
}
__device__ __forceinline__ void pv_d0(f32x16* o, int vb, bf16x8 pa0, bf16x8 pa1, bf16x8 pa2, bf16x8 pa3) {
    pv_one<0>(o[0], vb, pa0, pa1, pa2, pa3); pv_one<1>(o[1], vb, pa0, pa1, pa2, pa3); pv_one<2>(o[2], vb, pa0, pa1, pa2, pa3); pv_one<3>(o[3], vb, pa0, pa1, pa2, pa3);
}
__device__ __forceinline__ bf16x8 pack8(const float* x) { v4u w = {cvtpk(x[0], x[1]), cvtpk(x[2], x[3]), cvtpk(x[4], x[5]), cvtpk(x[6], x[7])}; return *reinterpret_cast<bf16x8*>(&w); }

#define GLDS16(gp, lp) __builtin_amdgcn_global_load_lds((const unsigned*)(gp), (LAS unsigned*)(lp), 16, 0, 0)
constexpr int AT_BUF = 40960;
__device__ __forceinline__ void attn_unit(Frame& F, int s, int h, int qb) {
    const int wid = F.wave, lane = F.lane, r32 = lane & 31, hi = lane >> 5;
    const int grow0 = (s < 16 ? 256 * s : NCTX + 1024 * (s - 16)) + 256 * qb;
    const int kvr0 = s < 16 ? 256 * s : NCTX + 1280 * (s - 16), NT = s < 16 ? 4 : 20;
    LAS char* L0 = (LAS char*)F.lds;
    LAS float* wsx = (LAS float*)(L0 + 2 * AT_BUF) + wid * 64; LAS float* li_l = wsx; LAS float* al_l = wsx + 32;
    bf16x8 qr[12];
    { const bf16* Qw = WSP(bf16, WS_Q) + (size_t)(grow0 + wid * 32 + r32) * QW + h * 192 + hi * 8;
#pragma unroll
      for (int d0 = 0; d0 < 12; ++d0) qr[d0] = *(const bf16x8*)(Qw + d0 * 16); }
    if (s >= 16) {
        const int t = 256 * qb + wid * 32 + r32; const float* ct = WSP(float, WS_ROPE) + t * 32; const float* stb = ct + 1024 * 32;
#pragma unroll
        for (int pr = 0; pr < 2; ++pr) { const int ib = 16 * pr + 8 * hi; float n1[8], n2[8];
#pragma unroll
            for (int j = 0; j < 8; ++j) { const float c = ct[ib + j], sn = stb[ib + j], x1 = bf2f(qr[8 + pr][j]), x2 = bf2f(qr[10 + pr][j]); n1[j] = x1 * c - x2 * sn; n2[j] = x1 * sn + x2 * c; }
            qr[8 + pr] = pack8(n1); qr[10 + pr] = pack8(n2); }
    }
    const bf16* KVb = WSP(bf16, WS_KV) + (size_t)kvr0 * 2048 + h * 256; const bf16* KRb = WSP(bf16, WS_KR) + (size_t)kvr0 * 64;
    int okn[2], ov[2], okr;
#pragma unroll
    for (int j = 0; j < 2; ++j) { const int p = 2 * wid + j;
        { const int row = 4 * p + (lane >> 4), ch = (lane & 15) ^ (row & 7); okn[j] = row * 2048 + 8 * ch; }
        { const int st = 2 * p + (lane >> 5), kk = 8 * (st >> 2) + ((lane & 31) >> 2), k = (kk & ~0xC) | ((kk & 4) << 1) | ((kk & 8) >> 1), col = 32 * (st & 3) + 8 * (lane & 3); ov[j] = k * 2048 + 128 + col; } }
    { const int row = 8 * wid + (lane >> 3), ch = (lane & 7) ^ ((row >> 1) & 7); okr = row * 64 + 8 * ch; }
#define AT_ISSUE(kt, b) do { LAS char* B_ = L0 + (b) * AT_BUF; const bf16* kv_ = KVb + (size_t)(kt) * (64 * 2048); \
        GLDS16(kv_ + ov[0], B_ + (2 * wid) * 1024); GLDS16(kv_ + ov[1], B_ + (2 * wid + 1) * 1024); \
        GLDS16(kv_ + okn[0], B_ + 16384 + (2 * wid) * 1024); GLDS16(kv_ + okn[1], B_ + 16384 + (2 * wid + 1) * 1024); \
        GLDS16(KRb + (size_t)(kt) * (64 * 64) + okr, B_ + 32768 + wid * 1024); } while (0)
    const int vb0 = (int)(unsigned)(size_t)L0 + v_rd_base(lane);
    float m_reg = -1e30f, l_reg = 0.f; f32x16 o[4];
#pragma unroll
    for (int d = 0; d < 4; ++d)
#pragma unroll
        for (int r = 0; r < 16; ++r) o[d][r] = 0.f;
    AT_ISSUE(0, 0);
    for (int kt = 0; kt < NT; ++kt) {
        VM_WAIT(); __syncthreads();
        if (kt + 1 < NT) AT_ISSUE(kt + 1, (kt + 1) & 1);
        const LAS char* Kn_lds = L0 + (kt & 1) * AT_BUF + 16384; const LAS char* Kr_lds = L0 + (kt & 1) * AT_BUF + 32768;
        f32x16 p0, p1;
#pragma unroll
        for (int r = 0; r < 16; ++r) { p0[r] = 0.f; p1[r] = 0.f; }
#pragma unroll
        for (int d0 = 0; d0 < 8; ++d0) { const int cb = (d0 * 16 + hi * 8) * 2;
            const bf16x8 b0 = *(const LAS bf16x8*)(Kn_lds + KSWZ(r32, cb)), b1 = *(const LAS bf16x8*)(Kn_lds + KSWZ(32 + r32, cb));
            p0 = __builtin_amdgcn_mfma_f32_32x32x16_bf16(b0, qr[d0], p0, 0, 0, 0); p1 = __builtin_amdgcn_mfma_f32_32x32x16_bf16(b1, qr[d0], p1, 0, 0, 0);
            if ((d0 & 3) == 3) SBAR(); }
#pragma unroll
        for (int d0 = 0; d0 < 4; ++d0) { const int ko = r32 * 128 + (((2 * d0 + hi) ^ ((r32 >> 1) & 7)) << 4);
            const bf16x8 b0 = *(const LAS bf16x8*)(Kr_lds + ko), b1 = *(const LAS bf16x8*)(Kr_lds + 32 * 128 + ko);
            p0 = __builtin_amdgcn_mfma_f32_32x32x16_bf16(b0, qr[8 + d0], p0, 0, 0, 0); p1 = __builtin_amdgcn_mfma_f32_32x32x16_bf16(b1, qr[8 + d0], p1, 0, 0, 0); }
        SBAR();
        float mn, alpha; bf16x8 pa0, pa1, pa2, pa3;
        partialSM(p0, p1, m_reg, mn, alpha);
        if (__any(alpha < 1.f)) { if (hi == 0) al_l[r32] = alpha; LDS_WAIT();
#pragma unroll
            for (int d = 0; d < 4; ++d)
#pragma unroll
                for (int r = 0; r < 16; ++r) o[d][r] *= al_l[crow(r, hi)]; }
        finishSM(p0, p1, alpha, l_reg, pa0, pa1, pa2, pa3); SBAR();
        pv_d0(o, vb0 + (kt & 1) * AT_BUF, pa0, pa1, pa2, pa3);
    }
    if (hi == 0) li_l[r32] = l_reg; LDS_WAIT();
    bf16* Ow = WSP(bf16, WS_MIX) + (size_t)(grow0 + wid * 32) * DM + h * 128 + r32;
#pragma unroll
    for (int r = 0; r < 16; ++r) { const int orow = crow(r, hi); const float rl = __builtin_amdgcn_rcpf(li_l[orow]);
#pragma unroll
        for (int d0 = 0; d0 < 4; ++d0) Ow[(size_t)orow * DM + d0 * 32] = f2bf(o[d0][r] * rl); }
#undef AT_ISSUE
}

__device__ __forceinline__ void four_unit(Frame& F, int s, int g, int ob) {
    const int wid = F.wave, lane = F.lane, r32 = lane & 31, hi = lane >> 5;
    const int T = s < 16 ? 256 : 1024, row0 = s < 16 ? 256 * s : NCTX + 1024 * (s - 16), NTH = T / 64, NT = 2 * NTH, ldp = 2 * T;
    LAS char* L0 = (LAS char*)F.lds;
    const bf16* Pw = (s < 16 ? WSP(bf16, WS_P256) : WSP(bf16, WS_P1024)) + (size_t)(256 * ob + wid * 32 + r32) * ldp + hi * 8;
    const bf16* Y = WSP(bf16, WS_Y) + (size_t)row0 * 1024 + g * 256;
    int ov[2];
#pragma unroll
    for (int j = 0; j < 2; ++j) { const int p = 2 * wid + j, st = 2 * p + (lane >> 5), kk = 8 * (st >> 2) + ((lane & 31) >> 2), k = (kk & ~0xC) | ((kk & 4) << 1) | ((kk & 8) >> 1), col = 32 * (st & 3) + 8 * (lane & 3); ov[j] = k * 1024 + col; }
    const int vb0 = (int)(unsigned)(size_t)L0 + v_rd_base(lane);
    bf16x8 na0, na1, na2, na3;
#define FO_ISSUE(kt, b) do { const int part_ = (kt) >= NTH ? 1 : 0; const bf16* yp_ = Y + (size_t)(64 * ((kt) - part_ * NTH)) * 1024 + part_ * 128; \
        GLDS16(yp_ + ov[0], L0 + (b) * 16384 + (2 * wid) * 1024); GLDS16(yp_ + ov[1], L0 + (b) * 16384 + (2 * wid + 1) * 1024); } while (0)
#define FO_LOADP(kt) do { na0 = *(const bf16x8*)(Pw + 64 * (kt)); na1 = *(const bf16x8*)(Pw + 64 * (kt) + 16); na2 = *(const bf16x8*)(Pw + 64 * (kt) + 32); na3 = *(const bf16x8*)(Pw + 64 * (kt) + 48); } while (0)
    f32x16 o[4];
#pragma unroll
    for (int d = 0; d < 4; ++d)
#pragma unroll
        for (int r = 0; r < 16; ++r) o[d][r] = 0.f;
    FO_ISSUE(0, 0); FO_LOADP(0);
    for (int kt = 0; kt < NT; ++kt) {
        VM_WAIT(); __syncthreads();
        const bf16x8 pa0 = na0, pa1 = na1, pa2 = na2, pa3 = na3;
        if (kt + 1 < NT) { FO_ISSUE(kt + 1, (kt + 1) & 1); FO_LOADP(kt + 1); }
        pv_d0(o, vb0 + (kt & 1) * 16384, pa0, pa1, pa2, pa3);
    }
    bf16* Ow = WSP(bf16, WS_MIX) + (size_t)(row0 + 256 * ob + wid * 32) * DM + 1024 + g * 128 + r32;
#pragma unroll
    for (int r = 0; r < 16; ++r) { const int orow = crow(r, hi);
#pragma unroll
        for (int d0 = 0; d0 < 4; ++d0) Ow[(size_t)orow * DM + d0 * 32] = f2bf(o[d0][r]); }
#undef FO_ISSUE
#undef FO_LOADP
}

constexpr int NUNITS = 704;
__device__ __forceinline__ void mixer_phase(Frame& F, int l) {
    gu32* ctr = F.ctl + CW_QUEUE + 64 * l;
    for (;;) {
        __syncthreads();
        if (F.tid == 0) F.MISC[0] = __hip_atomic_fetch_add(ctr, 1u, RLX_AGENT);
        __syncthreads();
        const int u = (int)F.MISC[0];
        if (u >= NUNITS) break;
        int ty, a, b, c;
        if (u < 64) { ty = 0; a = 16 + (u >> 4); b = (u & 15) >> 1; c = u & 1; }
        else if (u < 192) { const int i = u - 64; ty = 1; a = 16 + (i >> 5); b = (i >> 2) & 7; c = i & 3; }
        else if (u < 256) { const int i = u - 192; ty = 2; a = 16 + (i >> 4); b = (i >> 2) & 3; c = i & 3; }
        else if (u < 512) { const int i = u - 256; ty = 0; a = i >> 4; b = (i & 15) >> 1; c = i & 1; }
        else if (u < 640) { const int i = u - 512; ty = 1; a = i >> 3; b = i & 7; c = 0; }
        else { const int i = u - 640; ty = 2; a = i >> 2; b = i & 3; c = 0; }
        { int t_ = threadIdx.x; asm volatile("" : "+v"(t_)); F.tid = t_; F.lane = t_ & 63; F.wave = __builtin_amdgcn_readfirstlane(t_ >> 6); }
        if (ty == 0) scan_unit(F, l, a, b, c); else if (ty == 1) attn_unit(F, a, b, c); else four_unit(F, a, b, c);
    }
}

#ifndef MK_MODE
#define MK_MODE 1
#endif
struct Args { const float* in[NIN]; float* out; unsigned char* ws; int ph_lo, ph_hi, li, pad; };
__global__ void __launch_bounds__(NWAVES * 64, 2) mk_fwd(Args args) {
    extern __shared__ __attribute__((aligned(16))) unsigned char lds_raw[];
    Frame F;
    F.lds = (LAS unsigned char*)lds_raw;
    F.MISC = (volatile LAS unsigned*)(F.lds + MISC_OFF);
    F.tid = threadIdx.x; F.lane = F.tid & 63; F.wave = __builtin_amdgcn_readfirstlane(F.tid >> 6);
    F.G = gridDim.x; { const int bx = blockIdx.x; F.vcu = (F.G % 8 == 0) ? (bx % 8) * (F.G / 8) + bx / 8 : bx; }
    F.in = args.in; F.out = args.out; F.ws = args.ws; F.ctl = (gu32*)(args.ws + WS_CTL);
    for (int u = F.tid; u < (LDS_BYTES - LDSCTL_OFF) / 4; u += NWAVES * 64) ((LAS unsigned*)(F.lds + LDSCTL_OFF))[u] = 0u;
    __syncthreads();
    const int lo = args.ph_lo, hi = args.ph_hi;
    XcdBarrier bar; bar.bar = (unsigned*)(F.ctl + CW_BAR) + args.li * XCD_BAR_WORDS; bar.x = 0; bar.st = nullptr;
    if (hi - lo > 1) bar = xcd_barrier_post((unsigned*)(F.ctl + CW_BAR) + args.li * XCD_BAR_WORDS, F.MISC + 8);
#ifdef ONLY
#define KIND_ON(x) ((x) == ONLY)
#else
#define KIND_ON(x) true
#endif
#define IN(k) (lo <= (k) && (k) < hi)
#define RELANE() do { int t_ = threadIdx.x; asm volatile("" : "+v"(t_)); F.tid = t_; F.lane = t_ & 63; F.wave = __builtin_amdgcn_readfirstlane(t_ >> 6); } while (0)
#define SEAM(k) do { if (IN(k) && IN((k) + 1)) xcd_barrier(bar); } while (0)
    const int cb = (int)blockIdx.x;

    if (KIND_ON(0) && IN(0)) { RELANE(); p0_prologue(F); SEAM(0); }
    if (KIND_ON(1) && IN(1)) { RELANE(); norm_phase<0>(F, 0); SEAM(1); }
    for (int l = 0; l < DEPTH; ++l) {
        const int pb = 2 + 11 * l;
        if (KIND_ON(2) && IN(pb + 0)) {
            pg8::Gemm g{WSP(bf16, WS_H), WSP(bf16, WS_WIN) + (size_t)l * INP * DM, NTOK, INP, DM}; pg8::StaticOrder S; S.init(NTOK, INP, F.G, cb);
            pg8::EpiAny E{(void*)WSP(float, WS_PROJ), INP, 1};
            pg8::gemm_phase<pg8::EpiAny, pg8::StaticOrder, true, true>(F.lds + RING_OFF, g, S, E);
            SEAM(pb + 0);
        }
        if (KIND_ON(3) && IN(pb + 1)) { RELANE(); prep_phase(F, l); SEAM(pb + 1); }
        if (KIND_ON(4) && IN(pb + 2)) {
            for (int gi = 0; gi < 4; ++gi) {
                const bf16* A_; const bf16* B_; void* O_; int M_, N_, K_, f_, rot_;
                if (gi == 0) { A_ = WSP(bf16, WS_QN); B_ = WSP(bf16, WS_WUQ) + (size_t)l * QW * 512; O_ = WSP(bf16, WS_Q); M_ = NTOK; N_ = QW; K_ = 512; f_ = 0; rot_ = 0; }
                else if (gi == 1) { A_ = WSP(bf16, WS_XF); B_ = WSP(bf16, WS_MBD); O_ = WSP(bf16, WS_Y); M_ = NTOK; N_ = 1024; K_ = 512; f_ = 0; rot_ = 192; }
                else if (gi == 2) { A_ = WSP(bf16, WS_CKVA); B_ = WSP(bf16, WS_WUKV) + (size_t)l * 2048 * 256; O_ = WSP(bf16, WS_KV); M_ = KVROWS; N_ = 2048; K_ = 256; f_ = 0; rot_ = 64; }
                else { A_ = WSP(bf16, WS_AL); B_ = WSP(bf16, WS_WL) + (size_t)l * LORAN * 256; O_ = WSP(float, WS_LORA); M_ = NTOK; N_ = LORAN; K_ = 256; f_ = 1; rot_ = 96; }
                pg8::Gemm g{A_, B_, M_, N_, K_}; pg8::StaticOrder S; S.init(M_, N_, F.G, (cb + F.G - rot_ % F.G) % F.G);
                pg8::EpiAny E{O_, N_, f_};
                pg8::gemm_phase<pg8::EpiAny, pg8::StaticOrder, true, true>(F.lds + RING_OFF, g, S, E);
            }
            SEAM(pb + 2);
        }
        if (KIND_ON(5) && IN(pb + 3)) { RELANE(); mixer_phase(F, l); SEAM(pb + 3); }
        if (KIND_ON(6) && IN(pb + 4)) { RELANE(); post_phase(F, l); SEAM(pb + 4); }
        if (KIND_ON(7) && IN(pb + 5)) {
            pg8::Gemm g{WSP(bf16, WS_MIX), WSP(bf16, WS_WOUT) + (size_t)l * DM * DM, NTOK, DM, DM}; pg8::StaticOrder S; S.init(NTOK, DM, F.G, cb);
            pg8::EpiAny E{(void*)WSP(float, WS_O), DM, 1};
            pg8::gemm_phase<pg8::EpiAny, pg8::StaticOrder, true, true>(F.lds + RING_OFF, g, S, E);
            SEAM(pb + 5);
        }
        if (KIND_ON(8) && IN(pb + 6)) { RELANE(); norm_phase<1>(F, l); SEAM(pb + 6); }
        if (KIND_ON(9) && IN(pb + 7)) {
            pg8::Gemm g{WSP(bf16, WS_H), WSP(bf16, WS_WUP) + (size_t)l * UPN * DM, NTOK, UPN, DM}; pg8::StaticOrder S; S.init(NTOK, UPN, F.G, cb);
            pg8::EpiAny E{(void*)WSP(bf16, WS_U), UPN, 0};
            pg8::gemm_phase<pg8::EpiAny, pg8::StaticOrder, true, true>(F.lds + RING_OFF, g, S, E);
            SEAM(pb + 7);
        }
        if (KIND_ON(10) && IN(pb + 8)) { RELANE(); ffn_act_phase(F, l); SEAM(pb + 8); }
        if (KIND_ON(11) && IN(pb + 9)) {
            pg8::Gemm g{WSP(bf16, WS_ACT), WSP(bf16, WS_WDN) + (size_t)l * DM * DFF, NTOK, DM, DFF}; pg8::StaticOrder S; S.init(NTOK, DM, F.G, cb);
            pg8::EpiAny E{(void*)WSP(float, WS_O), DM, 1};
            pg8::gemm_phase<pg8::EpiAny, pg8::StaticOrder, true, true>(F.lds + RING_OFF, g, S, E);
            SEAM(pb + 9);
        }
        if (KIND_ON(12) && IN(pb + 10)) { RELANE(); norm_phase<2>(F, l); SEAM(pb + 10); }
    }
#undef IN
#undef SEAM
}

extern "C" void kernel_launch(void* const* d_in, const int* in_sizes, int n_in, void* d_out, int out_size, void* d_ws, size_t ws_size, hipStream_t stream) {
    static int grid = 0;
    if (grid == 0) {
        if (n_in != NIN || (size_t)out_size != OUT_END || ws_size < WS_END) { fprintf(stderr, "kernel_launch: built for %d inputs, %zu outputs, >= %zu bytes of workspace; got n_in %d, out %d, ws %zu; nothing launched\n", NIN, (size_t)OUT_END, (size_t)WS_END, n_in, out_size, ws_size); grid = -1; return; }
        int dev = 0, cus = 0, per_cu = 0;
        if (hipGetDevice(&dev) != hipSuccess || hipDeviceGetAttribute(&cus, hipDeviceAttributeMultiprocessorCount, dev) != hipSuccess) { fprintf(stderr, "kernel_launch: device query failed\n"); grid = -1; return; }
        if (hipFuncSetAttribute((const void*)mk_fwd, hipFuncAttributeMaxDynamicSharedMemorySize, LDS_BYTES) != hipSuccess) { fprintf(stderr, "kernel_launch: hipFuncSetAttribute failed\n"); grid = -1; return; }
        if (hipOccupancyMaxActiveBlocksPerMultiprocessor(&per_cu, (const void*)mk_fwd, NWAVES * 64, LDS_BYTES) != hipSuccess || per_cu < 1)
            fprintf(stderr, "kernel_launch: note: occupancy query reports %d workgroups per CU\n", per_cu);
        (void)hipGetLastError();
        grid = cus;
    }
    if (grid < 0) return;
    if (hipMemsetAsync((char*)d_ws + WS_CTL, 0, CTL_BYTES, stream) != hipSuccess) { fprintf(stderr, "kernel_launch: memset failed\n"); return; }
    Args a{};
    for (int i = 0; i < NIN; ++i) a.in[i] = (const float*)d_in[i];
    a.out = (float*)d_out; a.ws = (unsigned char*)d_ws; a.pad = 0;
#if MK_MODE == 1
    const int nl = 1; const int cuts[2] = {0, NPHASES};
#else
    const int nl = NPHASES; int cuts[NPHASES + 1]; for (int i = 0; i <= NPHASES; ++i) cuts[i] = i;
#endif
    for (int li = 0; li < nl; ++li) {
        a.ph_lo = cuts[li]; a.ph_hi = cuts[li + 1]; a.li = li;
        hipLaunchKernelGGL(mk_fwd, dim3(grid), dim3(NWAVES * 64), LDS_BYTES, stream, a);
        const hipError_t le = hipPeekAtLastError();
        if (le != hipSuccess) { fprintf(stderr, "kernel_launch: launch %d failed: %s\n", li, hipGetErrorName(le)); break; }
    }
}
```

Measured before the change: 5.948 ms.

## Store input projection in bf16, read Fourier input in place, defer weight prep

The input-projection GEMM now writes its output in bf16 instead of fp32, and the prep phase reads bf16. The Fourier GEMM reads its A operand straight from the projection buffer through a new row stride (lda), so the separate XF copy and its workspace go away. Weight transposition and adaLN modulation for later layers move out of the prologue into spare work units inside the mixer's dynamic queue for the previous layer, overlapping with attention and scan work. A REPMASK debug macro that repeats phases is also added. The bf16 projection lowers precision of the intermediate.

```diff
diff --git a/kernel.hip b/kernel.hip
--- a/kernel.hip
+++ b/kernel.hip
@@ -14,7 +14,7 @@
 __host__ __device__ __forceinline__ int perm32(int rho) { const int n = rho >> 4, i = rho & 15; return 8 * (i >> 2) + 4 * n + (i & 3); }
 
 struct Unit { int pm, pn; };
-struct Gemm { const bf16_t* A; const bf16_t* Bt; int M, N, K; };
+struct Gemm { const bf16_t* A; const bf16_t* Bt; int M, N, K, lda; };
 
 struct StaticOrder {
     int nM, nN, nwg, G, c;
@@ -83,10 +83,11 @@
     unsigned voffA[2], voffB[2];
 #pragma unroll
     for (int i = 0; i < 2; ++i) { int R, C; stage_rc(tid * 16 + i * 8192, R, C); const int Rb = Epi::PERM ? ((R & ~31) + perm32(R & 31)) : R;
-        voffA[i] = (unsigned)(R * K + C) * 2u; voffB[i] = (unsigned)(Rb * K + C) * 2u; }
+        voffA[i] = (unsigned)(R * g.lda + C) * 2u; voffB[i] = (unsigned)(Rb * K + C) * 2u; }
     const size_t kstep = (size_t)(BK * 2);
     const size_t hstep = (size_t)HALF * K * 2;
     const size_t tstep = 2 * hstep;
+    const size_t hstepA = (size_t)HALF * g.lda * 2, tstepA = 2 * hstepA;
     const unsigned ldsw = (unsigned)wid * 1024u;
     const int aoff = lds_byte(wr * 64 + fr, fq * 8), boff = lds_byte(wc * 32 + fr, fq * 8);
 #define PG8_SA(b, h) (((b) * 2 + (h)) * HTB)
@@ -113,16 +114,16 @@
 #pragma unroll
                 for (int n = 0; n < 2; ++n) acc[a][b][m][n] = (f32x4){0.f, 0.f, 0.f, 0.f};
     bf16x8 At[4][2], B0[2][2], B1[2][2];
-    const char* cA = (const char*)g.A + (size_t)cur.pm * tstep; const char* cB = (const char*)g.Bt + (size_t)cur.pn * tstep;
+    const char* cA = (const char*)g.A + (size_t)cur.pm * tstepA; const char* cB = (const char*)g.Bt + (size_t)cur.pn * tstep;
     S.a_ready(cur);
     if constexpr (SP2) {
-        PG8_STAGE(PG8_SB(0, 0), cB, voffB); PG8_STAGE(PG8_SB(0, 1), cB + hstep, voffB); PG8_STAGE(PG8_SA(0, 0), cA, voffA); PG8_STAGE(PG8_SA(0, 1), cA + hstep, voffA);
+        PG8_STAGE(PG8_SB(0, 0), cB, voffB); PG8_STAGE(PG8_SB(0, 1), cB + hstep, voffB); PG8_STAGE(PG8_SA(0, 0), cA, voffA); PG8_STAGE(PG8_SA(0, 1), cA + hstepA, voffA);
         if (wr == 1) PG8_BAR;
         PG8_WAIT_V(2); PG8_BAR;
         PG8_STAGE(PG8_SB(1, 0), cB + kstep, voffB); PG8_STAGE(PG8_SA(1, 0), cA + kstep, voffA); PG8_STAGE(PG8_SB(1, 1), cB + hstep + kstep, voffB);
         PG8_WAIT_V(6); PG8_BAR;
     } else {
-        PG8_STAGE(PG8_SB(0, 0), cB, voffB); PG8_STAGE(PG8_SA(0, 0), cA, voffA); PG8_STAGE(PG8_SB(0, 1), cB + hstep, voffB); PG8_STAGE(PG8_SA(0, 1), cA + hstep, voffA);
+        PG8_STAGE(PG8_SB(0, 0), cB, voffB); PG8_STAGE(PG8_SA(0, 0), cA, voffA); PG8_STAGE(PG8_SB(0, 1), cB + hstep, voffB); PG8_STAGE(PG8_SA(0, 1), cA + hstepA, voffA);
         if (wr == 1) PG8_BAR;
         PG8_WAIT_V(4); PG8_BAR;
         PG8_STAGE(PG8_SB(1, 0), cB + kstep, voffB); PG8_STAGE(PG8_SA(1, 0), cA + kstep, voffA); PG8_STAGE(PG8_SB(1, 1), cB + hstep + kstep, voffB);
@@ -130,7 +131,7 @@
     }
     for (;;) {
         const bool has_next = S.next(ui + 1, nxt);
-        const char* nA = has_next ? (const char*)g.A + (size_t)nxt.pm * tstep : cA; const char* nB = has_next ? (const char*)g.Bt + (size_t)nxt.pn * tstep : cB;
+        const char* nA = has_next ? (const char*)g.A + (size_t)nxt.pm * tstepA : cA; const char* nB = has_next ? (const char*)g.Bt + (size_t)nxt.pn * tstep : cB;
         for (int t = 0; t < nt; t += 2) {
             const bool last = (t == nt - 2);
             const char* a1 = cA + (size_t)(t + 1) * kstep;
@@ -138,16 +139,16 @@
             const char* a3 = a2 + kstep; const char* b3 = b2 + kstep;
             if (last && has_next) S.a_ready(nxt);
             if constexpr (SP2) {
-            PG8_LDB(B0, 0, 0); PG8_LDB(B1, 0, 1); PG8_SCHED; PG8_LDA(At, 0, 0); PG8_STAGE(PG8_SA(1, 1), a1 + hstep, voffA);
+            PG8_LDB(B0, 0, 0); PG8_LDB(B1, 0, 1); PG8_SCHED; PG8_LDA(At, 0, 0); PG8_STAGE(PG8_SA(1, 1), a1 + hstepA, voffA);
             PG8_WAIT_V(8); PG8_WAIT_L(0); PG8_BAR; PG8_MMA(0, 0, At, B0); PG8_MMA(0, 1, At, B1); PG8_BAR; PG8_SCHED;
             PG8_LDA(At, 0, 1); PG8_STAGE(PG8_SB(0, 0), b2, voffB); PG8_STAGE(PG8_SB(0, 1), b2 + hstep, voffB); PG8_STAGE(PG8_SA(0, 0), a2, voffA);
             PG8_WAIT_V(8); PG8_WAIT_L(0); PG8_BAR; PG8_MMA(1, 0, At, B0); PG8_MMA(1, 1, At, B1); PG8_BAR; PG8_SCHED;
-            PG8_LDB(B0, 1, 0); PG8_LDB(B1, 1, 1); PG8_SCHED; PG8_LDA(At, 1, 0); PG8_STAGE(PG8_SA(0, 1), a2 + hstep, voffA);
+            PG8_LDB(B0, 1, 0); PG8_LDB(B1, 1, 1); PG8_SCHED; PG8_LDA(At, 1, 0); PG8_STAGE(PG8_SA(0, 1), a2 + hstepA, voffA);
             PG8_WAIT_V(8); PG8_WAIT_L(0); PG8_BAR; PG8_MMA(0, 0, At, B0); PG8_MMA(0, 1, At, B1); PG8_BAR; PG8_SCHED;
             PG8_LDA(At, 1, 1); PG8_STAGE(PG8_SB(1, 0), b3, voffB); PG8_STAGE(PG8_SB(1, 1), b3 + hstep, voffB); PG8_STAGE(PG8_SA(1, 0), a3, voffA);
             PG8_WAIT_V(8); PG8_WAIT_L(0); PG8_BAR; PG8_MMA(1, 0, At, B0); PG8_MMA(1, 1, At, B1); PG8_BAR; PG8_SCHED;
             } else {
-            PG8_LDB(B0, 0, 0); PG8_SCHED; PG8_LDA(At, 0, 0); PG8_STAGE(PG8_SA(1, 1), a1 + hstep, voffA);
+            PG8_LDB(B0, 0, 0); PG8_SCHED; PG8_LDA(At, 0, 0); PG8_STAGE(PG8_SA(1, 1), a1 + hstepA, voffA);
             PG8_WAIT_L(8); PG8_BAR; PG8_WAIT_L(0); PG8_MMA(0, 0, At, B0); PG8_BAR; PG8_SCHED;
             PG8_LDB(B1, 0, 1); PG8_STAGE(PG8_SB(0, 0), b2, voffB);
             PG8_BAR; PG8_WAIT_L(0); PG8_MMA(0, 1, At, B1); PG8_BAR;
@@ -155,7 +156,7 @@
             PG8_BAR; PG8_WAIT_L(0); PG8_MMA(1, 0, At, B0); PG8_BAR; PG8_SCHED;
             PG8_STAGE(PG8_SB(0, 1), b2 + hstep, voffB);
             PG8_WAIT_V(6); PG8_BAR; PG8_MMA(1, 1, At, B1); PG8_BAR;
-            PG8_LDB(B0, 1, 0); PG8_SCHED; PG8_LDA(At, 1, 0); PG8_STAGE(PG8_SA(0, 1), a2 + hstep, voffA);
+            PG8_LDB(B0, 1, 0); PG8_SCHED; PG8_LDA(At, 1, 0); PG8_STAGE(PG8_SA(0, 1), a2 + hstepA, voffA);
             PG8_WAIT_L(8); PG8_BAR; PG8_WAIT_L(0); PG8_MMA(0, 0, At, B0); PG8_BAR; PG8_SCHED;
             PG8_LDB(B1, 1, 1); PG8_STAGE(PG8_SB(1, 0), b3, voffB);
             PG8_BAR; PG8_WAIT_L(0); PG8_MMA(0, 1, At, B1); PG8_BAR;
@@ -221,11 +222,10 @@
 constexpr size_t WS_WDN   = WS_WUP + A256((size_t)4 * UPN * DM * 2);
 constexpr size_t WS_H     = WS_WDN + A256((size_t)4 * DM * DFF * 2);
 constexpr size_t WS_PROJ  = WS_H + A256((size_t)NTOK * DM * 2);
-constexpr size_t WS_QN    = WS_PROJ + A256((size_t)NTOK * INP * 4);
+constexpr size_t WS_QN    = WS_PROJ + A256((size_t)NTOK * INP * 2);
 constexpr size_t WS_CKVA  = WS_QN + A256((size_t)NTOK * 512 * 2);
 constexpr size_t WS_KR    = WS_CKVA + A256((size_t)KVROWS * 256 * 2);
-constexpr size_t WS_XF    = WS_KR + A256((size_t)KVROWS * 64 * 2);
-constexpr size_t WS_AL    = WS_XF + A256((size_t)NTOK * 512 * 2);
+constexpr size_t WS_AL    = WS_KR + A256((size_t)KVROWS * 64 * 2);
 constexpr size_t WS_RC    = WS_AL + A256((size_t)NTOK * 256 * 2);
 constexpr size_t WS_KC    = WS_RC + A256((size_t)NTOK * 512 * 4);
 constexpr size_t WS_VC    = WS_KC + A256((size_t)NTOK * 512 * 4);
@@ -368,20 +368,41 @@
         *(GAS v4u*)(WT + (size_t)(n0 + n) * K + k0 + 8 * c) = o; }
     LDS_WAIT(); asm volatile("" ::: "memory");
 }
+constexpr int I_IN = (DM / 64) * (INW / 32), I_UQ = (512 / 64) * (QW / 32), I_UKV = (256 / 64) * (2048 / 32), I_OUT = (DM / 64) * (DM / 32), I_UP = (DM / 64) * (UPN / 32), I_DN = (DFF / 64) * (DM / 32);
+constexpr int I_LAYER = I_IN + I_UQ + I_UKV + I_OUT + I_UP + I_DN;
+__device__ __forceinline__ void convert_wave_item(Frame& F, int l, int r, LAS float* scr) {
+    if (r < I_IN) { p0_transpose_item(F.in[I_WIN] + (size_t)l * DM * INW, DM, INW, WSP(bf16, WS_WIN) + (size_t)l * INP * DM, scr, r, F.lane); return; } r -= I_IN;
+    if (r < I_UQ) { p0_transpose_item(F.in[I_WUQ] + (size_t)l * 512 * QW, 512, QW, WSP(bf16, WS_WUQ) + (size_t)l * QW * 512, scr, r, F.lane); return; } r -= I_UQ;
+    if (r < I_UKV) { p0_transpose_item(F.in[I_WUKV] + (size_t)l * 256 * 2048, 256, 2048, WSP(bf16, WS_WUKV) + (size_t)l * 2048 * 256, scr, r, F.lane); return; } r -= I_UKV;
+    if (r < I_OUT) { p0_transpose_item(F.in[I_WOUT] + (size_t)l * DM * DM, DM, DM, WSP(bf16, WS_WOUT) + (size_t)l * DM * DM, scr, r, F.lane); return; } r -= I_OUT;
+    if (r < I_UP) { p0_transpose_item(F.in[I_WUP] + (size_t)l * DM * UPN, DM, UPN, WSP(bf16, WS_WUP) + (size_t)l * UPN * DM, scr, r, F.lane); return; } r -= I_UP;
+    p0_transpose_item(F.in[I_WDOWN] + (size_t)l * DFF * DM, DFF, DM, WSP(bf16, WS_WDN) + (size_t)l * DM * DFF, scr, r, F.lane);
+}
+__device__ __forceinline__ void mod_block_item(Frame& F, int l, int ch) {
+    LAS float* sc = (LAS float*)(F.lds);
+    LAS float* red = (LAS float*)(F.lds + 40960);
+    for (int i = F.tid; i < 5 * 2048; i += 512) { const int cd = i >> 11, k = i & 2047; const float x = (cd == 0) ? F.in[I_CCTX][k] : F.in[I_C][(cd - 1) * 2048 + k]; sc[i] = x * sigmoidf_(x); }
+    __syncthreads();
+    const int kh = F.lane >> 5, c4 = F.lane & 31;
+    const float* wp = F.in[I_WMOD] + (size_t)l * DM * 12288 + (size_t)ch * 128 + 4 * c4;
+    f32x4 a0 = {0.f, 0.f, 0.f, 0.f}, a1 = a0, a2 = a0, a3 = a0, a4 = a0;
+#pragma unroll 8
+    for (int i = 0; i < 128; ++i) { const int k = 256 * F.wave + 2 * i + kh; const f32x4 wv = *(const f32x4*)(wp + (size_t)k * 12288);
+        a0 += wv * sc[k]; a1 += wv * sc[2048 + k]; a2 += wv * sc[4096 + k]; a3 += wv * sc[6144 + k]; a4 += wv * sc[8192 + k]; }
+    const int part = F.wave * 2 + kh;
+    *(LAS f32x4*)(red + (part * 5 + 0) * 128 + 4 * c4) = a0; *(LAS f32x4*)(red + (part * 5 + 1) * 128 + 4 * c4) = a1; *(LAS f32x4*)(red + (part * 5 + 2) * 128 + 4 * c4) = a2;
+    *(LAS f32x4*)(red + (part * 5 + 3) * 128 + 4 * c4) = a3; *(LAS f32x4*)(red + (part * 5 + 4) * 128 + 4 * c4) = a4;
+    __syncthreads();
+    for (int i = F.tid; i < 640; i += 512) { const int cd = i >> 7, col = i & 127; float s = F.in[I_BMOD][(size_t)l * 12288 + ch * 128 + col];
+#pragma unroll
+        for (int p = 0; p < 16; ++p) s += red[(p * 5 + cd) * 128 + col];
+        WSP(float, WS_MOD)[((size_t)l * 5 + cd) * 12288 + ch * 128 + col] = s; }
+    __syncthreads();
+}
 __device__ __forceinline__ void p0_prologue(Frame& F) {
     LAS float* scr = (LAS float*)(F.lds + RING_OFF + F.wave * 16384);
     const int gw = F.vcu * NWAVES + F.wave, NGW = F.G * NWAVES;
-    constexpr int I_IN = (DM / 64) * (INW / 32), I_UQ = (512 / 64) * (QW / 32), I_UKV = (256 / 64) * (2048 / 32), I_OUT = (DM / 64) * (DM / 32), I_UP = (DM / 64) * (UPN / 32), I_DN = (DFF / 64) * (DM / 32);
-    constexpr int I_LAYER = I_IN + I_UQ + I_UKV + I_OUT + I_UP + I_DN;
-    for (int it = gw; it < DEPTH * I_LAYER; it += NGW) {
-        const int l = it / I_LAYER; int r = it % I_LAYER;
-        if (r < I_IN) { p0_transpose_item(F.in[I_WIN] + (size_t)l * DM * INW, DM, INW, WSP(bf16, WS_WIN) + (size_t)l * INP * DM, scr, r, F.lane); continue; } r -= I_IN;
-        if (r < I_UQ) { p0_transpose_item(F.in[I_WUQ] + (size_t)l * 512 * QW, 512, QW, WSP(bf16, WS_WUQ) + (size_t)l * QW * 512, scr, r, F.lane); continue; } r -= I_UQ;
-        if (r < I_UKV) { p0_transpose_item(F.in[I_WUKV] + (size_t)l * 256 * 2048, 256, 2048, WSP(bf16, WS_WUKV) + (size_t)l * 2048 * 256, scr, r, F.lane); continue; } r -= I_UKV;
-        if (r < I_OUT) { p0_transpose_item(F.in[I_WOUT] + (size_t)l * DM * DM, DM, DM, WSP(bf16, WS_WOUT) + (size_t)l * DM * DM, scr, r, F.lane); continue; } r -= I_OUT;
-        if (r < I_UP) { p0_transpose_item(F.in[I_WUP] + (size_t)l * DM * UPN, DM, UPN, WSP(bf16, WS_WUP) + (size_t)l * UPN * DM, scr, r, F.lane); continue; } r -= I_UP;
-        p0_transpose_item(F.in[I_WDOWN] + (size_t)l * DFF * DM, DFF, DM, WSP(bf16, WS_WDN) + (size_t)l * DM * DFF, scr, r, F.lane);
-    }
+    for (int it = gw; it < I_LAYER; it += NGW) convert_wave_item(F, 0, it, scr);
     const long gt = (long)F.vcu * 512 + F.tid, NGT = (long)F.G * 512;
     for (long i = gt; i < (long)DEPTH * (INP - INW) * DM / 8; i += NGT) { const int l = (int)(i / ((INP - INW) * DM / 8)); const long r = i % ((INP - INW) * DM / 8);
         *(v4u*)(WSP(bf16, WS_WIN) + (size_t)l * INP * DM + (size_t)INW * DM + r * 8) = (v4u){0u, 0u, 0u, 0u}; }
@@ -401,31 +422,8 @@
     for (long i = gt; i < 1024 * 32; i += NGT) { const int t = (int)(i >> 5), ii = (int)(i & 31); const float pos = (ii < 16) ? (float)(t >> 6) : (float)(t & 63);
         const float inv = exp2f(-(float)(ii & 15) * (13.287712379549449f / 16.0f)); const float ang = pos * inv;
         WSP(float, WS_ROPE)[i] = cosf(ang); WSP(float, WS_ROPE)[1024 * 32 + i] = sinf(ang); }
-    {
-        LAS float* sc = (LAS float*)(F.lds);
-        LAS float* red = (LAS float*)(F.lds + 40960);
-        bool have = false;
-        for (int it = F.vcu; it < DEPTH * 96; it += F.G) {
-            if (!have) { __syncthreads();
-                for (int i = F.tid; i < 5 * 2048; i += 512) { const int cd = i >> 11, k = i & 2047; const float x = (cd == 0) ? F.in[I_CCTX][k] : F.in[I_C][(cd - 1) * 2048 + k]; sc[i] = x * sigmoidf_(x); }
-                __syncthreads(); have = true; }
-            const int l = it / 96, ch = it % 96, kh = F.lane >> 5, c4 = F.lane & 31;
-            const float* wp = F.in[I_WMOD] + (size_t)l * DM * 12288 + (size_t)ch * 128 + 4 * c4;
-            f32x4 a0 = {0.f, 0.f, 0.f, 0.f}, a1 = a0, a2 = a0, a3 = a0, a4 = a0;
-#pragma unroll 8
-            for (int i = 0; i < 128; ++i) { const int k = 256 * F.wave + 2 * i + kh; const f32x4 wv = *(const f32x4*)(wp + (size_t)k * 12288);
-                a0 += wv * sc[k]; a1 += wv * sc[2048 + k]; a2 += wv * sc[4096 + k]; a3 += wv * sc[6144 + k]; a4 += wv * sc[8192 + k]; }
-            const int part = F.wave * 2 + kh;
-            *(LAS f32x4*)(red + (part * 5 + 0) * 128 + 4 * c4) = a0; *(LAS f32x4*)(red + (part * 5 + 1) * 128 + 4 * c4) = a1; *(LAS f32x4*)(red + (part * 5 + 2) * 128 + 4 * c4) = a2;
-            *(LAS f32x4*)(red + (part * 5 + 3) * 128 + 4 * c4) = a3; *(LAS f32x4*)(red + (part * 5 + 4) * 128 + 4 * c4) = a4;
-            __syncthreads();
-            for (int i = F.tid; i < 640; i += 512) { const int cd = i >> 7, col = i & 127; float s = F.in[I_BMOD][(size_t)l * 12288 + ch * 128 + col];
-#pragma unroll
-                for (int p = 0; p < 16; ++p) s += red[(p * 5 + cd) * 128 + col];
-                WSP(float, WS_MOD)[((size_t)l * 5 + cd) * 12288 + ch * 128 + col] = s; }
-            __syncthreads();
-        }
-    }
+    __syncthreads();
+    for (int it = F.vcu; it < 96; it += F.G) mod_block_item(F, 0, it);
 }
 
 template <int MODE> __device__ __forceinline__ void norm_phase(Frame& F, int l) {
@@ -473,33 +471,30 @@
 __device__ __forceinline__ int kv_row(int row) { return row < NCTX ? row : NCTX + ((row - NCTX) >> 10) * 1280 + 256 + ((row - NCTX) & 1023); }
 __device__ __forceinline__ void prep_phase(Frame& F, int l) {
     const int gw = F.vcu * NWAVES + F.wave, NGW = F.G * NWAVES, lane = F.lane;
-    const float* PROJ = WSP(float, WS_PROJ);
+    const bf16* PROJ = WSP(bf16, WS_PROJ);
     for (int row = gw; row < NTOK; row += NGW) {
-        const float* pr = PROJ + (size_t)row * INP;
+        const bf16* pr = PROJ + (size_t)row * INP;
         const int kvr = kv_row(row);
-        { f32x4 q0 = *(const f32x4*)(pr + 4 * lane), q1 = *(const f32x4*)(pr + 256 + 4 * lane);
-          float ss = q0.x * q0.x + q0.y * q0.y + q0.z * q0.z + q0.w * q0.w + q1.x * q1.x + q1.y * q1.y + q1.z * q1.z + q1.w * q1.w;
+        { const bf16x8 qv = *(const bf16x8*)(pr + 8 * lane); float q[8]; float ss = 0.f;
+#pragma unroll
+          for (int e = 0; e < 8; ++e) { q[e] = bf2f(qv[e]); ss += q[e] * q[e]; }
           const float rs = rsqrtf(wave_sum(ss) * (1.0f / 512.0f) + EPS);
-          const float* g = F.in[I_GQ] + (size_t)l * 512;
-          q0 = q0 * rs * *(const f32x4*)(g + 4 * lane); q1 = q1 * rs * *(const f32x4*)(g + 256 + 4 * lane);
-          bf16* qn = WSP(bf16, WS_QN) + (size_t)row * 512;
-          v2u w; w.x = cvtpk(q0.x, q0.y); w.y = cvtpk(q0.z, q0.w); *(v2u*)(qn + 4 * lane) = w; w.x = cvtpk(q1.x, q1.y); w.y = cvtpk(q1.z, q1.w); *(v2u*)(qn + 256 + 4 * lane) = w; }
-        { f32x4 kv = *(const f32x4*)(pr + OFF_KV + 4 * lane);
+          const float* g = F.in[I_GQ] + (size_t)l * 512 + 8 * lane; const f32x4 g0 = *(const f32x4*)g, g1 = *(const f32x4*)(g + 4);
+          v4u w; w.x = cvtpk(q[0] * rs * g0.x, q[1] * rs * g0.y); w.y = cvtpk(q[2] * rs * g0.z, q[3] * rs * g0.w); w.z = cvtpk(q[4] * rs * g1.x, q[5] * rs * g1.y); w.w = cvtpk(q[6] * rs * g1.z, q[7] * rs * g1.w);
+          *(v4u*)(WSP(bf16, WS_QN) + (size_t)row * 512 + 8 * lane) = w; }
+        { const s16x4 kvv = *(const s16x4*)(pr + OFF_KV + 4 * lane); f32x4 kv = {bf2f(kvv[0]), bf2f(kvv[1]), bf2f(kvv[2]), bf2f(kvv[3])};
           const float rs = rsqrtf(wave_sum(kv.x * kv.x + kv.y * kv.y + kv.z * kv.z + kv.w * kv.w) * (1.0f / 256.0f) + EPS);
           kv = kv * rs * *(const f32x4*)(F.in[I_GKV] + (size_t)l * 256 + 4 * lane);
           v2u w; w.x = cvtpk(kv.x, kv.y); w.y = cvtpk(kv.z, kv.w); *(v2u*)(WSP(bf16, WS_CKVA) + (size_t)kvr * 256 + 4 * lane) = w;
           if (row < NCTX) *(f32x4*)(F.out + OUT_CKV + ((size_t)((row >> 8) * DEPTH + l) * 256 + (row & 255)) * 256 + 4 * lane) = kv; }
-        { const float kr = pr[OFF_KR + lane]; float val = kr;
+        { const float kr = bf2f((short)pr[OFF_KR + lane]); float val = kr;
           if (row < NCTX) F.out[OUT_KR + ((size_t)((row >> 8) * DEPTH + l) * 256 + (row & 255)) * 64 + lane] = kr;
           else { const int t = (row - NCTX) & 1023, i = lane & 31; const float c = WSP(float, WS_ROPE)[t * 32 + i], s = WSP(float, WS_ROPE)[1024 * 32 + t * 32 + i];
               const float other = __shfl_xor(kr, 32); val = (lane < 32) ? kr * c - other * s : other * s + kr * c; }
           WSP(bf16, WS_KR)[(size_t)kvr * 64 + lane] = f2bf(val); }
-        { bf16* xf = WSP(bf16, WS_XF) + (size_t)row * 512;
-#pragma unroll
-          for (int j = 0; j < 2; ++j) { const f32x4 v = *(const f32x4*)(pr + OFF_XF + 4 * lane + 256 * j); v2u w; w.x = cvtpk(v.x, v.y); w.y = cvtpk(v.z, v.w); *(v2u*)(xf + 4 * lane + 256 * j) = w; } }
         { bf16* al = WSP(bf16, WS_AL) + (size_t)row * 256;
-          al[lane] = f2bf(tanhf(pr[OFF_WLO + lane])); al[64 + lane] = f2bf(pr[OFF_ALO + lane]);
-          const f32x2 g = *(const f32x2*)(pr + OFF_GLO + 2 * lane); *(unsigned*)(al + 128 + 2 * lane) = cvtpk(sigmoidf_(g.x), sigmoidf_(g.y)); }
+          al[lane] = f2bf(tanhf(bf2f((short)pr[OFF_WLO + lane]))); al[64 + lane] = pr[OFF_ALO + lane];
+          const unsigned gg = *(const unsigned*)(pr + OFF_GLO + 2 * lane); *(unsigned*)(al + 128 + 2 * lane) = cvtpk(sigmoidf_(__uint_as_float(gg << 16)), sigmoidf_(__uint_as_float(gg & 0xffff0000u))); }
     }
     for (int it = gw; it < (NTOK / 32) * 24; it += NGW) {
         const int chunk = it / 24, grp = it % 24, row0 = 32 * chunk, which = grp >> 3, hh = grp & 7;
@@ -509,10 +504,10 @@
         const float w0 = cw[ch], w1 = cw[1536 + ch], w2 = cw[3072 + ch];
         const float kk = F.in[I_RKK][(size_t)l * 512 + cc];
         float* dst = WSP(float, which == 0 ? WS_RC : (which == 1 ? WS_KC : WS_VC));
-        const float* src = PROJ + OFF_RKV + ch;
-        float prev = row0 > s0 ? src[(size_t)(row0 - 1) * INP] : 0.f, cur = src[(size_t)row0 * INP];
+        const bf16* src = PROJ + OFF_RKV + ch;
+        float prev = row0 > s0 ? bf2f((short)src[(size_t)(row0 - 1) * INP]) : 0.f, cur = bf2f((short)src[(size_t)row0 * INP]);
 #pragma unroll 4
-        for (int i = 0; i < 32; ++i) { const int row = row0 + i; const float nxt = (row + 1 < send) ? src[(size_t)(row + 1) * INP] : 0.f;
+        for (int i = 0; i < 32; ++i) { const int row = row0 + i; const float nxt = (row + 1 < send) ? bf2f((short)src[(size_t)(row + 1) * INP]) : 0.f;
             const float o = prev * w0 + cur * w1 + nxt * w2; dst[(size_t)row * 512 + cc] = o;
             if (which == 1) { const float kap = o * kk; const float ss = wave_sum(kap * kap); if (lane == 0) WSP(float, WS_NK)[row * 8 + hh] = rsqrtf(ss + EPS); }
             prev = cur; cur = nxt; }
@@ -570,15 +565,21 @@
     }
 }
 
+constexpr int SC_STEP = 448, SC_BUF = 32 * SC_STEP;
 __device__ __forceinline__ void scan_unit(Frame& F, int l, int s, int h, int d) {
     const int tid = F.tid, lane = F.lane, wv = F.wave;
     const int T = s < 16 ? 256 : 1024, row0 = s < 16 ? 256 * s : NCTX + 1024 * (s - 16), NCH = T / 32;
     LAS float* SV = (LAS float*)F.lds;
-    LAS float* YS = (LAS float*)(F.lds + 98304);
+    LAS float* YS = (LAS float*)(F.lds + 2 * SC_BUF * 4);
     const int rp = lane >> 4, kq = lane & 15, rowA = 8 * wv + 2 * rp;
-    f32x4 st0 = {0.f, 0.f, 0.f, 0.f}, st1 = st0;
-    if (s >= 16) { const float* sp = F.in[I_ST] + ((((size_t)(s - 16) * DEPTH + l) * 2 + d) * 8 + h) * 4096 + rowA * 64 + 4 * kq; st0 = *(const f32x4*)sp; st1 = *(const f32x4*)(sp + 64); }
-    const int si = tid >> 4, sn = (tid & 15) * 4, cbase = 64 * h + sn;
+    f32x2 ST[4];
+    if (s >= 16) { const float* sp = F.in[I_ST] + ((((size_t)(s - 16) * DEPTH + l) * 2 + d) * 8 + h) * 4096 + rowA * 64 + 4 * kq; const f32x4 a = *(const f32x4*)sp, b = *(const f32x4*)(sp + 64);
+#pragma unroll
+        for (int k = 0; k < 4; ++k) ST[k] = (f32x2){a[k], b[k]}; }
+    else {
+#pragma unroll
+        for (int k = 0; k < 4; ++k) ST[k] = (f32x2){0.f, 0.f}; }
+    const int si = tid >> 4, sj = tid & 15, sn = sj * 4, cbase = 64 * h + sn;
     const f32x4 w0v = *(const f32x4*)(F.in[I_RW0] + ((size_t)l * 2 + d) * 512 + cbase), a0v = *(const f32x4*)(F.in[I_RA0] + ((size_t)l * 2 + d) * 512 + cbase);
     const f32x4 kkv = *(const f32x4*)(F.in[I_RKK] + (size_t)l * 512 + cbase), kav = *(const f32x4*)(F.in[I_RKA] + (size_t)l * 512 + cbase), rkv = *(const f32x4*)(F.in[I_RRK] + (size_t)l * 512 + cbase);
     float* Yout = WSP(float, d == 0 ? WS_YF : WS_YB); float* BON = WSP(float, WS_BON) + (size_t)d * NTOK * 8;
@@ -589,34 +590,45 @@
         gwp = *(const f32x4*)(LORA + row_ * LORAN + d * 512 + cbase); gap = *(const f32x4*)(LORA + row_ * LORAN + 1024 + d * 512 + cbase); gnk = NK[row_ * 8 + h]; } while (0)
 #define SCAN_WRITES(buf, c) do { const f32x4 kh_ = gk * kkv * gnk; f32x4 w_, a_; \
         _Pragma("unroll") for (int e = 0; e < 4; ++e) { w_[e] = __expf(-DECAY_SCALE * sigmoidf_(w0v[e] + gwp[e])); a_[e] = sigmoidf_(a0v[e] + gap[e]); } \
-        const f32x4 b_ = a_ * kh_, kt_ = gk * ((a_ - 1.0f) * kav + 1.0f); const f32x4 bb_ = gr * rkv * kt_; \
-        const float bon_ = allred16((bb_.x + bb_.y) + (bb_.z + bb_.w)); if ((tid & 15) == 0) BON[(size_t)SCAN_ROW(c) * 8 + h] = bon_; \
-        LAS float* p_ = SV + (buf) * 12288 + si * 384 + sn; *(LAS f32x4*)(p_) = w_; *(LAS f32x4*)(p_ + 64) = kh_; *(LAS f32x4*)(p_ + 128) = b_; *(LAS f32x4*)(p_ + 192) = kt_; \
-        *(LAS f32x4*)(p_ + 256) = gr; *(LAS f32x4*)(p_ + 320) = gv; } while (0)
+        const f32x4 b_ = a_ * kh_, kt_ = gk * ((a_ - 1.0f) * kav + 1.0f); const f32x4 bb_ = gr * rkv * kt_, br4_ = b_ * gr, kr4_ = kt_ * gr; \
+        const float bon_ = allred16((bb_.x + bb_.y) + (bb_.z + bb_.w)), br_ = allred16((br4_.x + br4_.y) + (br4_.z + br4_.w)), ktr_ = allred16((kr4_.x + kr4_.y) + (kr4_.z + kr4_.w)); \
+        if (sj == 0) BON[(size_t)SCAN_ROW(c) * 8 + h] = bon_; \
+        LAS float* p_ = SV + (buf) * SC_BUF + si * SC_STEP; *(LAS f32x4*)(p_ + sn) = w_; *(LAS f32x4*)(p_ + 64 + sn) = kh_; *(LAS f32x4*)(p_ + 128 + sn) = b_; *(LAS f32x4*)(p_ + 192 + sn) = kt_; \
+        *(LAS f32x4*)(p_ + 256 + sn) = gr; *(LAS f32x4*)(p_ + 320 + 8 * sj) = (f32x4){gv.x, gv.y, br_, ktr_}; *(LAS f32x4*)(p_ + 324 + 8 * sj) = (f32x4){gv.z, gv.w, br_, ktr_}; } while (0)
     SCAN_LOADG(0); SCAN_WRITES(0, 0); __syncthreads();
+    const int vo = 4 * kq, ao = 320 + 4 * (4 * wv + rp);
     for (int c = 0; c < NCH; ++c) {
         if (c + 1 < NCH) SCAN_LOADG(c + 1);
-        const LAS float* sv = SV + (c & 1) * 12288; LAS float* ys = YS + (c & 1) * 2048;
-        f32x4 w4 = *(const LAS f32x4*)(sv + 4 * kq), kh4 = *(const LAS f32x4*)(sv + 64 + 4 * kq), b4 = *(const LAS f32x4*)(sv + 128 + 4 * kq), kt4 = *(const LAS f32x4*)(sv + 192 + 4 * kq), r4 = *(const LAS f32x4*)(sv + 256 + 4 * kq);
-        f32x2 v2 = *(const LAS f32x2*)(sv + 320 + rowA);
+        const LAS float* sv = SV + (c & 1) * SC_BUF; LAS float* ys = YS + (c & 1) * 2048;
+        f32x4 w4 = *(const LAS f32x4*)(sv + vo), kh4 = *(const LAS f32x4*)(sv + 64 + vo), b4 = *(const LAS f32x4*)(sv + 128 + vo), kt4 = *(const LAS f32x4*)(sv + 192 + vo), r4 = *(const LAS f32x4*)(sv + 256 + vo), ax = *(const LAS f32x4*)(sv + ao);
 #pragma unroll 4
         for (int i = 0; i < 32; ++i) {
-            const LAS float* pn = sv + ((i + 1) & 31) * 384;
-            const f32x4 nw = *(const LAS f32x4*)(pn + 4 * kq), nkh = *(const LAS f32x4*)(pn + 64 + 4 * kq), nb = *(const LAS f32x4*)(pn + 128 + 4 * kq), nkt = *(const LAS f32x4*)(pn + 192 + 4 * kq), nr = *(const LAS f32x4*)(pn + 256 + 4 * kq);
-            const f32x2 nv = *(const LAS f32x2*)(pn + 320 + rowA);
-            float sk0 = (st0.x * kh4.x + st0.y * kh4.y) + (st0.z * kh4.z + st0.w * kh4.w), sk1 = (st1.x * kh4.x + st1.y * kh4.y) + (st1.z * kh4.z + st1.w * kh4.w);
-            sk0 = allred16(sk0); sk1 = allred16(sk1);
-            st0 = st0 * w4 - b4 * sk0 + kt4 * v2.x; st1 = st1 * w4 - b4 * sk1 + kt4 * v2.y;
-            float y0 = (st0.x * r4.x + st0.y * r4.y) + (st0.z * r4.z + st0.w * r4.w), y1 = (st1.x * r4.x + st1.y * r4.y) + (st1.z * r4.z + st1.w * r4.w);
-            y0 = allred16(y0); y1 = allred16(y1);
-            if (kq == 0) *(LAS f32x2*)(ys + i * 64 + rowA) = (f32x2){y0, y1};
-            w4 = nw; kh4 = nkh; b4 = nb; kt4 = nkt; r4 = nr; v2 = nv;
+            const LAS float* pn = sv + ((i + 1) & 31) * SC_STEP;
+            const f32x4 nw = *(const LAS f32x4*)(pn + vo), nkh = *(const LAS f32x4*)(pn + 64 + vo), nb = *(const LAS f32x4*)(pn + 128 + vo), nkt = *(const LAS f32x4*)(pn + 192 + vo), nr = *(const LAS f32x4*)(pn + 256 + vo), nax = *(const LAS f32x4*)(pn + ao);
+            f32x2 SW[4];
+#pragma unroll
+            for (int k = 0; k < 4; ++k) SW[k] = ST[k] * w4[k];
+            f32x2 P = ST[0] * kh4[0], A = SW[0] * r4[0];
+#pragma unroll
+            for (int k = 1; k < 4; ++k) { P += ST[k] * kh4[k]; A += SW[k] * r4[k]; }
+            float p0 = P.x, p1 = P.y, q0 = A.x, q1 = A.y;
+            p0 += dpp_mov<0xB1>(p0); p1 += dpp_mov<0xB1>(p1); q0 += dpp_mov<0xB1>(q0); q1 += dpp_mov<0xB1>(q1);
+            p0 += dpp_mov<0x4E>(p0); p1 += dpp_mov<0x4E>(p1); q0 += dpp_mov<0x4E>(q0); q1 += dpp_mov<0x4E>(q1);
+            p0 += dpp_mov<0x141>(p0); p1 += dpp_mov<0x141>(p1); q0 += dpp_mov<0x141>(q0); q1 += dpp_mov<0x141>(q1);
+            p0 += dpp_mov<0x140>(p0); p1 += dpp_mov<0x140>(p1); q0 += dpp_mov<0x140>(q0); q1 += dpp_mov<0x140>(q1);
+            const f32x2 SK = {p0, p1}, V2 = {ax.x, ax.y};
+            const f32x2 Y = (f32x2){q0, q1} - SK * ax.z + V2 * ax.w;
+#pragma unroll
+            for (int k = 0; k < 4; ++k) ST[k] = SW[k] - SK * b4[k] + V2 * kt4[k];
+            if (kq == 0) *(LAS f32x2*)(ys + i * 64 + rowA) = Y;
+            w4 = nw; kh4 = nkh; b4 = nb; kt4 = nkt; r4 = nr; ax = nax;
         }
         if (c + 1 < NCH) SCAN_WRITES((c + 1) & 1, c + 1);
         __syncthreads();
         *(f32x4*)(Yout + (size_t)SCAN_ROW(c) * 512 + cbase) = *(const LAS f32x4*)(ys + si * 64 + sn);
     }
-    if (s < 16) { float* op = F.out + OUT_ST + ((((size_t)s * DEPTH + l) * 2 + d) * 8 + h) * 4096 + rowA * 64 + 4 * kq; *(f32x4*)op = st0; *(f32x4*)(op + 64) = st1; }
+    if (s < 16) { float* op = F.out + OUT_ST + ((((size_t)s * DEPTH + l) * 2 + d) * 8 + h) * 4096 + rowA * 64 + 4 * kq;
+        *(f32x4*)op = (f32x4){ST[0].x, ST[1].x, ST[2].x, ST[3].x}; *(f32x4*)(op + 64) = (f32x4){ST[0].y, ST[1].y, ST[2].y, ST[3].y}; }
 #undef SCAN_ROW
 #undef SCAN_LOADG
 #undef SCAN_WRITES
@@ -786,15 +798,23 @@
 #undef FO_LOADP
 }
 
-constexpr int NUNITS = 704;
-__device__ __forceinline__ void mixer_phase(Frame& F, int l) {
-    gu32* ctr = F.ctl + CW_QUEUE + 64 * l;
+constexpr int NUNITS = 704, CV_PER_UNIT = 64, NCVU = (I_LAYER + CV_PER_UNIT - 1) / CV_PER_UNIT, NMODU = 96;
+__device__ __forceinline__ void mixer_phase(Frame& F, int lq) {
+    const int l = lq & 3; gu32* ctr = F.ctl + CW_QUEUE + 64 * lq;
+    const int ntot = (l < DEPTH - 1 && lq < 4) ? NUNITS + NCVU + NMODU : NUNITS;
     for (;;) {
         __syncthreads();
         if (F.tid == 0) F.MISC[0] = __hip_atomic_fetch_add(ctr, 1u, RLX_AGENT);
         __syncthreads();
         const int u = (int)F.MISC[0];
-        if (u >= NUNITS) break;
+        if (u >= ntot) break;
+        { int t_ = threadIdx.x; asm volatile("" : "+v"(t_)); F.tid = t_; F.lane = t_ & 63; F.wave = __builtin_amdgcn_readfirstlane(t_ >> 6); }
+        if (u >= NUNITS) {
+            if (u < NUNITS + NCVU) { LAS float* scr = (LAS float*)(F.lds + RING_OFF + F.wave * 16384); const int base = (u - NUNITS) * CV_PER_UNIT + F.wave * (CV_PER_UNIT / NWAVES);
+                for (int i = 0; i < CV_PER_UNIT / NWAVES; ++i) if (base + i < I_LAYER) convert_wave_item(F, l + 1, base + i, scr); }
+            else mod_block_item(F, l + 1, u - NUNITS - NCVU);
+            continue;
+        }
         int ty, a, b, c;
         if (u < 64) { ty = 0; a = 16 + (u >> 4); b = (u & 15) >> 1; c = u & 1; }
         else if (u < 192) { const int i = u - 64; ty = 1; a = 16 + (i >> 5); b = (i >> 2) & 7; c = i & 3; }
@@ -802,7 +822,6 @@
         else if (u < 512) { const int i = u - 256; ty = 0; a = i >> 4; b = (i & 15) >> 1; c = i & 1; }
         else if (u < 640) { const int i = u - 512; ty = 1; a = i >> 3; b = i & 7; c = 0; }
         else { const int i = u - 640; ty = 2; a = i >> 2; b = i & 3; c = 0; }
-        { int t_ = threadIdx.x; asm volatile("" : "+v"(t_)); F.tid = t_; F.lane = t_ & 63; F.wave = __builtin_amdgcn_readfirstlane(t_ >> 6); }
         if (ty == 0) scan_unit(F, l, a, b, c); else if (ty == 1) attn_unit(F, a, b, c); else four_unit(F, a, b, c);
     }
 }
@@ -830,54 +849,62 @@
 #define KIND_ON(x) true
 #endif
 #define IN(k) (lo <= (k) && (k) < hi)
+#ifndef REPMASK
+#define REPMASK 0
+#endif
+#define NREP(kind) (1 + ((REPMASK >> (kind)) & 1))
 #define RELANE() do { int t_ = threadIdx.x; asm volatile("" : "+v"(t_)); F.tid = t_; F.lane = t_ & 63; F.wave = __builtin_amdgcn_readfirstlane(t_ >> 6); } while (0)
 #define SEAM(k) do { if (IN(k) && IN((k) + 1)) xcd_barrier(bar); } while (0)
     const int cb = (int)blockIdx.x;
 
-    if (KIND_ON(0) && IN(0)) { RELANE(); p0_prologue(F); SEAM(0); }
-    if (KIND_ON(1) && IN(1)) { RELANE(); norm_phase<0>(F, 0); SEAM(1); }
+    if (KIND_ON(0) && IN(0)) { for (int rep = 0; rep < NREP(0); ++rep) { RELANE(); p0_prologue(F); } SEAM(0); }
+    if (KIND_ON(1) && IN(1)) { for (int rep = 0; rep < NREP(1); ++rep) { RELANE(); norm_phase<0>(F, 0); } SEAM(1); }
     for (int l = 0; l < DEPTH; ++l) {
         const int pb = 2 + 11 * l;
         if (KIND_ON(2) && IN(pb + 0)) {
-            pg8::Gemm g{WSP(bf16, WS_H), WSP(bf16, WS_WIN) + (size_t)l * INP * DM, NTOK, INP, DM}; pg8::StaticOrder S; S.init(NTOK, INP, F.G, cb);
-            pg8::EpiAny E{(void*)WSP(float, WS_PROJ), INP, 1};
-            pg8::gemm_phase<pg8::EpiAny, pg8::StaticOrder, true, true>(F.lds + RING_OFF, g, S, E);
+            for (int rep = 0; rep < NREP(2); ++rep) {
+            pg8::Gemm g{WSP(bf16, WS_H), WSP(bf16, WS_WIN) + (size_t)l * INP * DM, NTOK, INP, DM, DM}; pg8::StaticOrder S; S.init(NTOK, INP, F.G, cb);
+            pg8::EpiAny E{(void*)WSP(bf16, WS_PROJ), INP, 0};
+            pg8::gemm_phase<pg8::EpiAny, pg8::StaticOrder, true, true>(F.lds + RING_OFF, g, S, E); }
             SEAM(pb + 0);
         }
-        if (KIND_ON(3) && IN(pb + 1)) { RELANE(); prep_phase(F, l); SEAM(pb + 1); }
+        if (KIND_ON(3) && IN(pb + 1)) { for (int rep = 0; rep < NREP(3); ++rep) { RELANE(); prep_phase(F, l); } SEAM(pb + 1); }
         if (KIND_ON(4) && IN(pb + 2)) {
-            for (int gi = 0; gi < 4; ++gi) {
-                const bf16* A_; const bf16* B_; void* O_; int M_, N_, K_, f_, rot_;
-                if (gi == 0) { A_ = WSP(bf16, WS_QN); B_ = WSP(bf16, WS_WUQ) + (size_t)l * QW * 512; O_ = WSP(bf16, WS_Q); M_ = NTOK; N_ = QW; K_ = 512; f_ = 0; rot_ = 0; }
-                else if (gi == 1) { A_ = WSP(bf16, WS_XF); B_ = WSP(bf16, WS_MBD); O_ = WSP(bf16, WS_Y); M_ = NTOK; N_ = 1024; K_ = 512; f_ = 0; rot_ = 192; }
-                else if (gi == 2) { A_ = WSP(bf16, WS_CKVA); B_ = WSP(bf16, WS_WUKV) + (size_t)l * 2048 * 256; O_ = WSP(bf16, WS_KV); M_ = KVROWS; N_ = 2048; K_ = 256; f_ = 0; rot_ = 64; }
-                else { A_ = WSP(bf16, WS_AL); B_ = WSP(bf16, WS_WL) + (size_t)l * LORAN * 256; O_ = WSP(float, WS_LORA); M_ = NTOK; N_ = LORAN; K_ = 256; f_ = 1; rot_ = 96; }
-                pg8::Gemm g{A_, B_, M_, N_, K_}; pg8::StaticOrder S; S.init(M_, N_, F.G, (cb + F.G - rot_ % F.G) % F.G);
+            for (int gi = 0; gi < 4 * NREP(4); ++gi) {
+                const bf16* A_; const bf16* B_; void* O_; int M_, N_, K_, f_, rot_, lda_;
+                if ((gi & 3) == 0) { A_ = WSP(bf16, WS_QN); B_ = WSP(bf16, WS_WUQ) + (size_t)l * QW * 512; O_ = WSP(bf16, WS_Q); M_ = NTOK; N_ = QW; K_ = 512; f_ = 0; rot_ = 0; lda_ = 512; }
+                else if ((gi & 3) == 1) { A_ = WSP(bf16, WS_PROJ) + OFF_XF; B_ = WSP(bf16, WS_MBD); O_ = WSP(bf16, WS_Y); M_ = NTOK; N_ = 1024; K_ = 512; f_ = 0; rot_ = 192; lda_ = INP; }
+                else if ((gi & 3) == 2) { A_ = WSP(bf16, WS_CKVA); B_ = WSP(bf16, WS_WUKV) + (size_t)l * 2048 * 256; O_ = WSP(bf16, WS_KV); M_ = KVROWS; N_ = 2048; K_ = 256; f_ = 0; rot_ = 64; lda_ = 256; }
+                else { A_ = WSP(bf16, WS_AL); B_ = WSP(bf16, WS_WL) + (size_t)l * LORAN * 256; O_ = WSP(float, WS_LORA); M_ = NTOK; N_ = LORAN; K_ = 256; f_ = 1; rot_ = 96; lda_ = 256; }
+                pg8::Gemm g{A_, B_, M_, N_, K_, lda_}; pg8::StaticOrder S; S.init(M_, N_, F.G, (cb + F.G - rot_ % F.G) % F.G);
                 pg8::EpiAny E{O_, N_, f_};
                 pg8::gemm_phase<pg8::EpiAny, pg8::StaticOrder, true, true>(F.lds + RING_OFF, g, S, E);
             }
             SEAM(pb + 2);
         }
-        if (KIND_ON(5) && IN(pb + 3)) { RELANE(); mixer_phase(F, l); SEAM(pb + 3); }
-        if (KIND_ON(6) && IN(pb + 4)) { RELANE(); post_phase(F, l); SEAM(pb + 4); }
+        if (KIND_ON(5) && IN(pb + 3)) { for (int rep = 0; rep < NREP(5); ++rep) { RELANE(); mixer_phase(F, l + 4 * rep); } SEAM(pb + 3); }
+        if (KIND_ON(6) && IN(pb + 4)) { for (int rep = 0; rep < NREP(6); ++rep) { RELANE(); post_phase(F, l); } SEAM(pb + 4); }
         if (KIND_ON(7) && IN(pb + 5)) {
-            pg8::Gemm g{WSP(bf16, WS_MIX), WSP(bf16, WS_WOUT) + (size_t)l * DM * DM, NTOK, DM, DM}; pg8::StaticOrder S; S.init(NTOK, DM, F.G, cb);
+            for (int rep = 0; rep < NREP(7); ++rep) {
+            pg8::Gemm g{WSP(bf16, WS_MIX), WSP(bf16, WS_WOUT) + (size_t)l * DM * DM, NTOK, DM, DM, DM}; pg8::StaticOrder S; S.init(NTOK, DM, F.G, cb);
             pg8::EpiAny E{(void*)WSP(float, WS_O), DM, 1};
-            pg8::gemm_phase<pg8::EpiAny, pg8::StaticOrder, true, true>(F.lds + RING_OFF, g, S, E);
+            pg8::gemm_phase<pg8::EpiAny, pg8::StaticOrder, true, true>(F.lds + RING_OFF, g, S, E); }
             SEAM(pb + 5);
         }
         if (KIND_ON(8) && IN(pb + 6)) { RELANE(); norm_phase<1>(F, l); SEAM(pb + 6); }
         if (KIND_ON(9) && IN(pb + 7)) {
-            pg8::Gemm g{WSP(bf16, WS_H), WSP(bf16, WS_WUP) + (size_t)l * UPN * DM, NTOK, UPN, DM}; pg8::StaticOrder S; S.init(NTOK, UPN, F.G, cb);
+            for (int rep = 0; rep < NREP(9); ++rep) {
+            pg8::Gemm g{WSP(bf16, WS_H), WSP(bf16, WS_WUP) + (size_t)l * UPN * DM, NTOK, UPN, DM, DM}; pg8::StaticOrder S; S.init(NTOK, UPN, F.G, cb);
             pg8::EpiAny E{(void*)WSP(bf16, WS_U), UPN, 0};
-            pg8::gemm_phase<pg8::EpiAny, pg8::StaticOrder, true, true>(F.lds + RING_OFF, g, S, E);
+            pg8::gemm_phase<pg8::EpiAny, pg8::StaticOrder, true, true>(F.lds + RING_OFF, g, S, E); }
             SEAM(pb + 7);
         }
-        if (KIND_ON(10) && IN(pb + 8)) { RELANE(); ffn_act_phase(F, l); SEAM(pb + 8); }
+        if (KIND_ON(10) && IN(pb + 8)) { for (int rep = 0; rep < NREP(10); ++rep) { RELANE(); ffn_act_phase(F, l); } SEAM(pb + 8); }
         if (KIND_ON(11) && IN(pb + 9)) {
-            pg8::Gemm g{WSP(bf16, WS_ACT), WSP(bf16, WS_WDN) + (size_t)l * DM * DFF, NTOK, DM, DFF}; pg8::StaticOrder S; S.init(NTOK, DM, F.G, cb);
+            for (int rep = 0; rep < NREP(11); ++rep) {
+            pg8::Gemm g{WSP(bf16, WS_ACT), WSP(bf16, WS_WDN) + (size_t)l * DM * DFF, NTOK, DM, DFF, DFF}; pg8::StaticOrder S; S.init(NTOK, DM, F.G, cb);
             pg8::EpiAny E{(void*)WSP(float, WS_O), DM, 1};
-            pg8::gemm_phase<pg8::EpiAny, pg8::StaticOrder, true, true>(F.lds + RING_OFF, g, S, E);
+            pg8::gemm_phase<pg8::EpiAny, pg8::StaticOrder, true, true>(F.lds + RING_OFF, g, S, E); }
             SEAM(pb + 9);
         }
         if (KIND_ON(12) && IN(pb + 10)) { RELANE(); norm_phase<2>(F, l); SEAM(pb + 10); }
```

Result: no change. 5.868 ms (-1.3%).
